# Performance work log

Hardware: AMD Instinct MI355X
Metric: run time of the kernel (lower is better)

The kernel has to match this reference:

```python
"""Hybrid autoregressive decoder trunk: DEPTH post-norm (DeepNorm) layers.
Each layer has two sub-layers.
1. Gated parallel token-mixing sub-layer. Three branches read the same input through one combined input projection:
   (A) dilated sliding-window causal attention with (window, dilation) head groups (128,1), (512,4) and (2048,16), plus a shared T5 relative-position bias; per-head outputs of the groups are combined weighted by their softmax denominators.
   (B) chunked causal gMLP spatial gating.
   (C) S5 complex-diagonal state-space layer followed by a GLU.
   Each branch output is projected to D_MODEL, the branches are merged by per-channel sigmoid gates computed from the input, and one output projection follows.
2. SwiGLU FFN sub-layer.
Each sub-layer ends with x <- LayerNorm(alpha * x + sublayer(x)).
Input x: (BATCH, SEQ, D_MODEL) float32. Output: (BATCH, SEQ, D_MODEL).
"""
import math
import jax
import jax.numpy as jnp
from jax import lax
import numpy as np

D_MODEL = 2048
BATCH = 8
SEQ = 4096
DEPTH = 4

ATT_PATTERNS = ((128, 1), (512, 4), (2048, 16))
N_GROUPS_A = len(ATT_PATTERNS)
HEADS_PER_GROUP = 8
HEAD_DIM = 64
N_HEADS_A = N_GROUPS_A * HEADS_PER_GROUP
QKV_WIDTH_A = N_HEADS_A * HEAD_DIM
WIDTH_A = HEADS_PER_GROUP * HEAD_DIM
ATT_BLOCK = 128
N_REL_BUCKETS = 32
REL_MAX_DIST = 2048
NEG_INF = -1e30
CHUNK = 128
WIDTH_B = 768
N_GROUPS_B = 6
GROUP_B = WIDTH_B // N_GROUPS_B
WIDTH_C = 768
SSM_GROUP = 16
N_GROUPS_C = WIDTH_C // SSM_GROUP
SSM_STATE = 64
DT_MIN = 1e-3
DT_MAX = 1e-1
N_BRANCH = 3
D_FF = -(-8 * D_MODEL // (3 * 256)) * 256
ALPHA = (2 * DEPTH) ** 0.25
BETA = (8 * DEPTH) ** -0.25
IN_SPLIT = (QKV_WIDTH_A, QKV_WIDTH_A, QKV_WIDTH_A, 2 * WIDTH_B, WIDTH_C, N_BRANCH * D_MODEL)
IN_COLS = sum(IN_SPLIT)


def _layer_norm(x, g, b, eps=1e-5):
    xf = x.astype(jnp.float32)
    mu = jnp.mean(xf, axis=-1, keepdims=True)
    var = jnp.mean(jnp.square(xf - mu), axis=-1, keepdims=True)
    return ((xf - mu) * lax.rsqrt(var + eps) * g + b).astype(x.dtype)


def _t5_bucket(dist):
    max_exact = N_REL_BUCKETS // 2
    d = np.maximum(dist, 1).astype(np.float32)
    scale = (N_REL_BUCKETS - max_exact) / math.log(REL_MAX_DIST / max_exact)
    large = max_exact + (np.log(d / max_exact) * scale).astype(np.int32)
    large = np.minimum(large, N_REL_BUCKETS - 1)
    return np.where(dist < max_exact, dist, large).astype(np.int32)


def _band_steps():
    i = np.arange(ATT_BLOCK)[:, None]
    kk = np.arange(2 * ATT_BLOCK)[None, :]
    return ATT_BLOCK + i - kk


def _group_rel_bias(rel_bias, g, dilation):
    bucket = _t5_bucket(np.maximum(_band_steps(), 0) * dilation)
    cols = rel_bias[:, g * HEADS_PER_GROUP:(g + 1) * HEADS_PER_GROUP]
    return jnp.transpose(cols[bucket], (2, 0, 1)).astype(jnp.float32)


def _dilated_window_attention(q, k, v, bias, dilation, n_steps):
    '''Causal attention of position t over t - dilation*j, j = 0..n_steps.
    q, k, v: (B, S, H, hd). Returns o (B, S, H, hd) float32 and log-denominator (B, S, H).'''
    bsz, s, h, hd = q.shape
    L = s // dilation
    nb = -(-L // ATT_BLOCK)
    lp = nb * ATT_BLOCK

    def to_streams(t):
        t = t.reshape(bsz, L, dilation, h, hd).transpose(0, 2, 1, 3, 4)
        return jnp.pad(t, ((0, 0), (0, 0), (0, lp - L), (0, 0), (0, 0)))

    def to_band(t):
        t = jnp.pad(t, ((0, 0), (0, 0), (ATT_BLOCK, 0), (0, 0), (0, 0)))
        t = t.reshape(bsz, dilation, nb + 1, ATT_BLOCK, h, hd)
        return jnp.concatenate([t[:, :, :-1], t[:, :, 1:]], axis=3)

    qb = to_streams(q).reshape(bsz, dilation, nb, ATT_BLOCK, h, hd)
    kb = to_band(to_streams(k))
    vb = to_band(to_streams(v))
    steps = _band_steps()
    key_idx = (np.arange(nb)[:, None] - 1) * ATT_BLOCK + np.arange(2 * ATT_BLOCK)[None, :]
    mask = ((steps >= 0) & (steps <= n_steps))[None, None] & (key_idx >= 0)[:, None, None, :]
    logits = jnp.einsum('brnqhd,brnkhd->brnhqk', qb, kb, preferred_element_type=jnp.float32)
    logits = jnp.where(mask, logits * (hd ** -0.5) + bias, NEG_INF)
    m = jnp.max(logits, axis=-1, keepdims=True)
    p = jnp.exp(logits - m)
    den = jnp.sum(p, axis=-1, keepdims=True)
    o = jnp.einsum('brnhqk,brnkhd->brnqhd', p, vb.astype(jnp.float32)) / jnp.swapaxes(den, 3, 4)
    lse = jnp.swapaxes((m + jnp.log(den))[..., 0], 3, 4)
    o = o.reshape(bsz, dilation, lp, h, hd)[:, :, :L].transpose(0, 2, 1, 3, 4).reshape(bsz, s, h, hd)
    lse = lse.reshape(bsz, dilation, lp, h)[:, :, :L].transpose(0, 2, 1, 3).reshape(bsz, s, h)
    return o, lse


def _spatial_gating(z, ln_g, ln_b, w_s, b_s):
    '''z: (B, S, 2*WIDTH_B) after GELU. Returns u * (W_s LN(v) + b) within causal 128-chunks.'''
    bsz, s, _ = z.shape
    u, v = jnp.split(z, 2, axis=-1)
    v = _layer_norm(v, ln_g, ln_b)
    vc = v.reshape(bsz, s // CHUNK, CHUNK, N_GROUPS_B, GROUP_B)
    w = jnp.tril(w_s)
    mixed = jnp.einsum('gts,bnsgc->bntgc', w, vc) + jnp.transpose(b_s)[:, :, None]
    return u * mixed.reshape(bsz, s, WIDTH_B)


def _ssm_combine(e1, e2):
    a1r, a1i, b1r, b1i = e1
    a2r, a2i, b2r, b2i = e2
    return (a2r * a1r - a2i * a1i,
            a2r * a1i + a2i * a1r,
            a2r * b1r - a2i * b1i + b2r,
            a2r * b1i + a2i * b1r + b2i)


def _s5(u, lam_re, lam_im, log_dt, b_re, b_im, c_re, c_im, d_skip):
    '''u: (B, S, WIDTH_C). Per group g: x_t = Abar x_{t-1} + Bbar u_t; y_t = Re(C x_t) + D u_t.'''
    bsz, s, _ = u.shape
    f32 = jnp.float32
    uf = u.astype(f32)
    ug = uf.reshape(bsz, s, N_GROUPS_C, SSM_GROUP)
    lr = lam_re.astype(f32)
    li = lam_im.astype(f32)
    dt = jnp.exp(log_dt.astype(f32))[:, None]
    mag = jnp.exp(lr * dt)
    ab_re = mag * jnp.cos(li * dt)
    ab_im = mag * jnp.sin(li * dt)
    nrm = lr * lr + li * li
    cr = ((ab_re - 1.0) * lr + ab_im * li) / nrm
    ci = (ab_im * lr - (ab_re - 1.0) * li) / nrm
    bb_re = cr[..., None] * b_re - ci[..., None] * b_im
    bb_im = cr[..., None] * b_im + ci[..., None] * b_re
    bu_re = jnp.einsum('bsgh,gph->bsgp', ug, bb_re.astype(f32))
    bu_im = jnp.einsum('bsgh,gph->bsgp', ug, bb_im.astype(f32))
    a_re = jnp.broadcast_to(ab_re[None, None], (1, s, N_GROUPS_C, SSM_STATE))
    a_im = jnp.broadcast_to(ab_im[None, None], (1, s, N_GROUPS_C, SSM_STATE))
    _, _, xr, xi = lax.associative_scan(_ssm_combine, (a_re, a_im, bu_re, bu_im), axis=1)
    y = (jnp.einsum('bsgp,ghp->bsgh', xr, c_re.astype(f32))
         - jnp.einsum('bsgp,ghp->bsgh', xi, c_im.astype(f32)))
    return y.reshape(bsz, s, WIDTH_C) + d_skip.astype(f32) * uf


def setup_inputs(seed: int = 0) -> dict:
    key = jax.random.key(seed)
    ks = iter(jax.random.split(key, 32))
    nrm = lambda shape, scale: jax.random.normal(next(ks), shape, jnp.float32) * scale
    gain = lambda shape: 1.0 + nrm(shape, 0.02)
    n_idx = jnp.arange(SSM_STATE, dtype=jnp.float32)
    return {
        'x': nrm((BATCH, SEQ, D_MODEL), 1.0),
        'w_in': nrm((DEPTH, D_MODEL, IN_COLS), D_MODEL ** -0.5),
        'b_in': nrm((DEPTH, IN_COLS), 0.02),
        'rel_bias': nrm((N_REL_BUCKETS, N_HEADS_A), 0.1),
        'sgu_ln_g': gain((DEPTH, WIDTH_B)),
        'sgu_ln_b': nrm((DEPTH, WIDTH_B), 0.02),
        'w_s': nrm((DEPTH, N_GROUPS_B, CHUNK, CHUNK), CHUNK ** -0.5),
        'b_s': gain((DEPTH, N_GROUPS_B, CHUNK)),
        'lam_re': -0.5 + nrm((DEPTH, N_GROUPS_C, SSM_STATE), 0.01),
        'lam_im': math.pi * n_idx + nrm((DEPTH, N_GROUPS_C, SSM_STATE), 0.01),
        'log_dt': jax.random.uniform(next(ks), (DEPTH, N_GROUPS_C), jnp.float32,
                                     minval=math.log(DT_MIN), maxval=math.log(DT_MAX)),
        'b_re': nrm((DEPTH, N_GROUPS_C, SSM_STATE, SSM_GROUP), (2 * SSM_GROUP) ** -0.5),
        'b_im': nrm((DEPTH, N_GROUPS_C, SSM_STATE, SSM_GROUP), (2 * SSM_GROUP) ** -0.5),
        'c_re': nrm((DEPTH, N_GROUPS_C, SSM_GROUP, SSM_STATE), SSM_STATE ** -0.5),
        'c_im': nrm((DEPTH, N_GROUPS_C, SSM_GROUP, SSM_STATE), SSM_STATE ** -0.5),
        'd_skip': nrm((DEPTH, WIDTH_C), 1.0),
        'w_glu': nrm((DEPTH, WIDTH_C, WIDTH_C), WIDTH_C ** -0.5),
        'b_glu': nrm((DEPTH, WIDTH_C), 0.02),
        'w_pa': nrm((DEPTH, WIDTH_A, D_MODEL), WIDTH_A ** -0.5),
        'w_pb': nrm((DEPTH, WIDTH_B, D_MODEL), WIDTH_B ** -0.5),
        'w_pc': nrm((DEPTH, WIDTH_C, D_MODEL), WIDTH_C ** -0.5),
        'w_o': nrm((DEPTH, D_MODEL, D_MODEL), BETA * D_MODEL ** -0.5),
        'ln1_g': gain((DEPTH, D_MODEL)),
        'ln1_b': nrm((DEPTH, D_MODEL), 0.02),
        'w_ffn_in': nrm((DEPTH, D_MODEL, 2 * D_FF), D_MODEL ** -0.5),
        'w_ffn_out': nrm((DEPTH, D_FF, D_MODEL), BETA * D_FF ** -0.5),
        'ln2_g': gain((DEPTH, D_MODEL)),
        'ln2_b': nrm((DEPTH, D_MODEL), 0.02),
    }


def reference(x, w_in, b_in, rel_bias, sgu_ln_g, sgu_ln_b, w_s, b_s, lam_re, lam_im, log_dt,
              b_re, b_im, c_re, c_im, d_skip, w_glu, b_glu, w_pa, w_pb, w_pc, w_o,
              ln1_g, ln1_b, w_ffn_in, w_ffn_out, ln2_g, ln2_b):
    dt = x.dtype
    bsz, s, _ = x.shape
    offs = np.cumsum(IN_SPLIT)[:-1].tolist()
    group_bias = [_group_rel_bias(rel_bias, g, dil) for g, (_, dil) in enumerate(ATT_PATTERNS)]
    for l in range(DEPTH):
        proj = x @ w_in[l] + b_in[l]
        q, k, v, zb, uc, gl = jnp.split(proj, offs, axis=-1)
        q = q.reshape(bsz, s, N_HEADS_A, HEAD_DIM)
        k = k.reshape(bsz, s, N_HEADS_A, HEAD_DIM)
        v = v.reshape(bsz, s, N_HEADS_A, HEAD_DIM)
        outs, lses = [], []
        for g, (window, dil) in enumerate(ATT_PATTERNS):
            sl = slice(g * HEADS_PER_GROUP, (g + 1) * HEADS_PER_GROUP)
            o_g, lse_g = _dilated_window_attention(q[:, :, sl], k[:, :, sl], v[:, :, sl],
                                                   group_bias[g], dil, window // dil)
            outs.append(o_g)
            lses.append(lse_g)
        wts = jax.nn.softmax(jnp.stack(lses, axis=0), axis=0)
        ya = jnp.sum(wts[..., None] * jnp.stack(outs, axis=0), axis=0)
        ya = ya.reshape(bsz, s, WIDTH_A).astype(dt)
        yb = _spatial_gating(jax.nn.gelu(zb), sgu_ln_g[l], sgu_ln_b[l], w_s[l], b_s[l]).astype(dt)
        yc = jax.nn.gelu(_s5(uc, lam_re[l], lam_im[l], log_dt[l], b_re[l], b_im[l],
                             c_re[l], c_im[l], d_skip[l]))
        yc = (yc * jax.nn.sigmoid(yc @ w_glu[l] + b_glu[l])).astype(dt)
        gates = jax.nn.sigmoid(gl.reshape(bsz, s, N_BRANCH, D_MODEL))
        merged = (gates[:, :, 0] * (ya @ w_pa[l]) + gates[:, :, 1] * (yb @ w_pb[l])
                  + gates[:, :, 2] * (yc @ w_pc[l]))
        x = _layer_norm(ALPHA * x + merged @ w_o[l], ln1_g[l], ln1_b[l]).astype(dt)
        gate_f, up = jnp.split(x @ w_ffn_in[l], 2, axis=-1)
        f = (jax.nn.silu(gate_f) * up) @ w_ffn_out[l]
        x = _layer_norm(ALPHA * x + f, ln2_g[l], ln2_b[l]).astype(dt)
    return x
```

## Files before the change

kernel.hip:

```cpp
#include <hip/hip_runtime.h>
#include <cstdio>
#include <cstdint>

#ifndef MK_MULTI
#define MK_MULTI 0
#endif

#ifndef MK_REPEAT
#define MK_REPEAT (-1)
#endif
#define REP(tag) for (int rep_ = 0; rep_ < ((MK_REPEAT) == (tag) ? 2 : 1); ++rep_)
#define GAS __attribute__((address_space(1)))
#define LAS __attribute__((address_space(3)))
typedef unsigned short bf16_t;
typedef short bf16x8 __attribute__((ext_vector_type(8)));
typedef float f32x4 __attribute__((ext_vector_type(4)));
typedef float f32x2 __attribute__((ext_vector_type(2)));
typedef float f32x16 __attribute__((ext_vector_type(16)));
typedef unsigned u32x4 __attribute__((ext_vector_type(4)));
typedef unsigned u32x2 __attribute__((ext_vector_type(2)));

constexpr int DM = 2048, BATCH = 8, SEQ = 4096, DEPTH = 4, MTOK = BATCH * SEQ;
constexpr int NCOLS_IN = 13056, DFF = 5632;
constexpr float ALPHA = 1.681792830507429f;
constexpr float LN_EPS = 1e-5f;
constexpr float LOG2E = 1.4426950408889634f, LN2 = 0.6931471805599453f;
constexpr int NPH = 14;

__device__ const unsigned char T5B[3][129] = {
 {0,1,2,3,4,5,6,7,8,9,10,11,12,13,14,15,16,16,16,16,16,16,17,17,17,17,17,17,17,17,18,18,18,18,18,18,18,18,18,18,19,19,19,19,19,19,19,19,19,19,19,19,19,19,20,20,20,20,20,20,20,20,20,20,20,20,20,20,20,20,20,20,20,21,21,21,21,21,21,21,21,21,21,21,21,21,21,21,21,21,21,21,21,21,21,21,21,21,21,22,22,22,22,22,22,22,22,22,22,22,22,22,22,22,22,22,22,22,22,22,22,22,22,22,22,22,22,22,22},
 {0,4,8,12,16,16,17,17,18,18,19,19,19,19,20,20,20,20,20,21,21,21,21,21,21,22,22,22,22,22,22,22,22,22,23,23,23,23,23,23,23,23,23,23,23,23,24,24,24,24,24,24,24,24,24,24,24,24,24,24,24,24,25,25,25,25,25,25,25,25,25,25,25,25,25,25,25,25,25,25,25,25,25,26,26,26,26,26,26,26,26,26,26,26,26,26,26,26,26,26,26,26,26,26,26,26,26,26,26,26,26,26,26,27,27,27,27,27,27,27,27,27,27,27,27,27,27,27,27},
 {0,16,18,19,20,21,21,22,22,23,23,23,24,24,24,24,25,25,25,25,25,26,26,26,26,26,26,26,26,27,27,27,27,27,27,27,27,27,27,28,28,28,28,28,28,28,28,28,28,28,28,28,29,29,29,29,29,29,29,29,29,29,29,29,29,29,29,29,29,29,30,30,30,30,30,30,30,30,30,30,30,30,30,30,30,30,30,30,30,30,30,30,30,30,30,31,31,31,31,31,31,31,31,31,31,31,31,31,31,31,31,31,31,31,31,31,31,31,31,31,31,31,31,31,31,31,31,31,31}};

typedef __bf16 bf16x2_t __attribute__((ext_vector_type(2)));
__device__ __forceinline__ unsigned cvt_pk_bf16(float lo, float hi) { const f32x2 v = {lo, hi}; return __builtin_bit_cast(unsigned, __builtin_convertvector(v, bf16x2_t)); }
__device__ __forceinline__ float bf_lo(unsigned w) { return __uint_as_float(w << 16); }
__device__ __forceinline__ float bf_hi(unsigned w) { return __uint_as_float(w & 0xffff0000u); }
__device__ __forceinline__ float fast_sigmoid(float x) { return __builtin_amdgcn_rcpf(1.0f + __builtin_amdgcn_exp2f(-LOG2E * x)); }
__device__ __forceinline__ float gelu_tanh(float x) {
    const float u = x * (1.0f + 0.044715f * x * x);
    return x * __builtin_amdgcn_rcpf(1.0f + __builtin_amdgcn_exp2f(-2.0f * 0.7978845608028654f * LOG2E * u));
}
__device__ __forceinline__ float silu(float x) { return x * fast_sigmoid(x); }
__device__ __forceinline__ void unpack8(const u32x4 w, float (&f)[8]) {
    f[0] = bf_lo(w.x); f[1] = bf_hi(w.x); f[2] = bf_lo(w.y); f[3] = bf_hi(w.y); f[4] = bf_lo(w.z); f[5] = bf_hi(w.z); f[6] = bf_lo(w.w); f[7] = bf_hi(w.w);
}
__device__ __forceinline__ u32x4 pack8(const float (&f)[8]) {
    u32x4 w; w.x = cvt_pk_bf16(f[0], f[1]); w.y = cvt_pk_bf16(f[2], f[3]); w.z = cvt_pk_bf16(f[4], f[5]); w.w = cvt_pk_bf16(f[6], f[7]); return w;
}
__device__ __forceinline__ float shfl_xor_l(float v, int o, int lane) { return __int_as_float(__builtin_amdgcn_ds_bpermute((lane ^ o) << 2, __float_as_int(v))); }
__device__ __forceinline__ float wave_sum(float v, int lane) {
#pragma unroll
    for (int o = 1; o < 64; o <<= 1) v += shfl_xor_l(v, o, lane);
    return v;
}

namespace pg8 {
constexpr int BM = 256, BK = 64, HALF = 128, HTB = HALF * BK * 2, STAGE_BYTES = 8 * HTB, NXCD = 8, WGM = 8;
__host__ __device__ __forceinline__ int lds_byte(int r, int c) { const int st = (r >> 4) * 2 + (c >> 5), rr = r & 15, cc = c & 31, ob = rr * 64 + cc * 2; return st * 1024 + (ob ^ (((ob >> 9) & 1) << 5)); }
__host__ __device__ __forceinline__ void stage_rc(int b, int& R, int& C) { const int st = b / 1024, sb = b % 1024, swz = sb ^ (((sb >> 9) & 1) << 5); R = (st >> 1) * 16 + swz / 64; C = (st & 1) * 32 + (swz % 64) / 2; }
__host__ __device__ __forceinline__ int perm32(int rho) { const int n = rho >> 4, i = rho & 15; return 8 * (i >> 2) + 4 * n + (i & 3); }

struct Unit { int pm, pn, g; };
struct OpDesc { unsigned rs, ks; int cshift; unsigned cstride; };
__device__ __forceinline__ OpDesc dense_op(int K) { OpDesc d; d.rs = (unsigned)K * 2u; d.ks = 128u; d.cshift = 6; d.cstride = 0u; return d; }
__device__ __forceinline__ unsigned op_off(const OpDesc& d, int R, int C) { return (unsigned)R * d.rs + (unsigned)(C >> d.cshift) * d.cstride + (unsigned)(C & ((1 << d.cshift) - 1)) * 2u; }

template <class Epi, class Sched>
__device__ __forceinline__ void gemm_phase(const int tid_in, LAS unsigned char* lds, const int K, const OpDesc dA, const OpDesc dB, const Sched& S, const Epi& E) {
    int tid = tid_in; asm volatile("" : "+v"(tid));
    const int wid = __builtin_amdgcn_readfirstlane(tid >> 6), lane = tid & 63, wr = wid >> 2, wc = wid & 3, fr = lane & 15, fq = lane >> 4;
    const int nt = K / BK;
    unsigned voffA[2], voffB[2];
#pragma unroll
    for (int i = 0; i < 2; ++i) { int R, C; stage_rc(tid * 16 + i * 8192, R, C); const int Rb = Epi::PERM ? ((R & ~31) + perm32(R & 31)) : R;
        voffA[i] = op_off(dA, R, C); voffB[i] = op_off(dB, Rb, C); }
    const size_t kstepA = dA.ks, kstepB = dB.ks;
    const size_t hstepA = (size_t)HALF * dA.rs, hstepB = (size_t)HALF * dB.rs;
    const unsigned ldsw = (unsigned)wid * 1024u;
    const int aoff = lds_byte(wr * 64 + fr, fq * 8), boff = lds_byte(wc * 32 + fr, fq * 8);
#define PG8_SA(b, h) (((b) * 2 + (h)) * HTB)
#define PG8_SB(b, h) ((4 + (b) * 2 + (h)) * HTB)
#define PG8_STAGE(bufoff, gbase, voff) do { _Pragma("unroll") for (int _i = 0; _i < 2; ++_i) \
        __builtin_amdgcn_global_load_lds((const unsigned*)((const char*)(gbase) + (voff)[_i]), (LAS unsigned*)(lds + (bufoff) + ldsw + _i * 8192), 16, 0, 0); } while (0)
#define PG8_LDA(dst, b, h) do { _Pragma("unroll") for (int m = 0; m < 4; ++m) _Pragma("unroll") for (int k = 0; k < 2; ++k) dst[m][k] = *(const LAS bf16x8*)(lds + PG8_SA(b, h) + aoff + m * 2048 + k * 1024); } while (0)
#define PG8_LDB(dst, b, h) do { _Pragma("unroll") for (int n = 0; n < 2; ++n) _Pragma("unroll") for (int k = 0; k < 2; ++k) dst[n][k] = *(const LAS bf16x8*)(lds + PG8_SB(b, h) + boff + n * 2048 + k * 1024); } while (0)
#define PG8_MMA(ai, bj, At, Bt) do { __builtin_amdgcn_s_setprio(1); _Pragma("unroll") for (int m = 0; m < 4; ++m) _Pragma("unroll") for (int n = 0; n < 2; ++n) _Pragma("unroll") for (int k = 0; k < 2; ++k) \
        acc[ai][bj][m][n] = __builtin_amdgcn_mfma_f32_16x16x32_bf16(Bt[n][k], At[m][k], acc[ai][bj][m][n], 0, 0, 0); __builtin_amdgcn_s_setprio(0); } while (0)
#define PG8_WAIT_V(n) asm volatile("s_waitcnt vmcnt(" #n ")" ::: "memory")
#define PG8_WAIT_L(n) asm volatile("s_waitcnt lgkmcnt(" #n ")" ::: "memory")
#define PG8_BAR __builtin_amdgcn_s_barrier()
#define PG8_SCHED __builtin_amdgcn_sched_barrier(0)
    Unit cur, nxt; int ui = 0;
    if (!S.next(0, cur)) return;
    f32x4 acc[2][2][4][2];
#pragma unroll
    for (int a = 0; a < 2; ++a)
#pragma unroll
        for (int b = 0; b < 2; ++b)
#pragma unroll
            for (int m = 0; m < 4; ++m)
#pragma unroll
                for (int n = 0; n < 2; ++n) acc[a][b][m][n] = (f32x4){0.f, 0.f, 0.f, 0.f};
    bf16x8 At[4][2], B0[2][2], B1[2][2];
    const char* cA = S.pA(cur); const char* cB = S.pB(cur);
    PG8_STAGE(PG8_SB(0, 0), cB, voffB); PG8_STAGE(PG8_SB(0, 1), cB + hstepB, voffB); PG8_STAGE(PG8_SA(0, 0), cA, voffA); PG8_STAGE(PG8_SA(0, 1), cA + hstepA, voffA);
    if (wr == 1) PG8_BAR;
    PG8_WAIT_V(2); PG8_BAR;
    PG8_STAGE(PG8_SB(1, 0), cB + kstepB, voffB); PG8_STAGE(PG8_SA(1, 0), cA + kstepA, voffA); PG8_STAGE(PG8_SB(1, 1), cB + hstepB + kstepB, voffB);
    PG8_WAIT_V(6); PG8_BAR;
    for (;;) {
        const bool has_next = S.next(ui + 1, nxt);
        const char* nA = has_next ? S.pA(nxt) : cA; const char* nB = has_next ? S.pB(nxt) : cB;
        for (int t = 0; t < nt; t += 2) {
            const bool last = (t == nt - 2);
            const char* a1 = cA + (size_t)(t + 1) * kstepA;
            const char* a2 = last ? nA : cA + (size_t)(t + 2) * kstepA; const char* b2 = last ? nB : cB + (size_t)(t + 2) * kstepB;
            const char* a3 = a2 + kstepA; const char* b3 = b2 + kstepB;
            PG8_LDB(B0, 0, 0); PG8_LDB(B1, 0, 1); PG8_SCHED; PG8_LDA(At, 0, 0); PG8_STAGE(PG8_SA(1, 1), a1 + hstepA, voffA);
            PG8_WAIT_V(8); PG8_WAIT_L(0); PG8_BAR; PG8_MMA(0, 0, At, B0); PG8_MMA(0, 1, At, B1); PG8_BAR; PG8_SCHED;
            PG8_LDA(At, 0, 1); PG8_STAGE(PG8_SB(0, 0), b2, voffB); PG8_STAGE(PG8_SB(0, 1), b2 + hstepB, voffB); PG8_STAGE(PG8_SA(0, 0), a2, voffA);
            PG8_WAIT_V(8); PG8_WAIT_L(0); PG8_BAR; PG8_MMA(1, 0, At, B0); PG8_MMA(1, 1, At, B1); PG8_BAR; PG8_SCHED;
            PG8_LDB(B0, 1, 0); PG8_LDB(B1, 1, 1); PG8_SCHED; PG8_LDA(At, 1, 0); PG8_STAGE(PG8_SA(0, 1), a2 + hstepA, voffA);
            PG8_WAIT_V(8); PG8_WAIT_L(0); PG8_BAR; PG8_MMA(0, 0, At, B0); PG8_MMA(0, 1, At, B1); PG8_BAR; PG8_SCHED;
            PG8_LDA(At, 1, 1); PG8_STAGE(PG8_SB(1, 0), b3, voffB); PG8_STAGE(PG8_SB(1, 1), b3 + hstepB, voffB); PG8_STAGE(PG8_SA(1, 0), a3, voffA);
            PG8_WAIT_V(8); PG8_WAIT_L(0); PG8_BAR; PG8_MMA(1, 0, At, B0); PG8_MMA(1, 1, At, B1); PG8_BAR; PG8_SCHED;
        }
        if (wr == 0) PG8_BAR;
        E(acc, cur, wr, wc, fr, fq);
        if (!has_next) break;
#pragma unroll
        for (int a = 0; a < 2; ++a)
#pragma unroll
            for (int b = 0; b < 2; ++b)
#pragma unroll
                for (int m = 0; m < 4; ++m)
#pragma unroll
                    for (int n = 0; n < 2; ++n) acc[a][b][m][n] = (f32x4){0.f, 0.f, 0.f, 0.f};
        cur = nxt; cA = nA; cB = nB; ++ui;
        if (wr == 1) PG8_BAR;
    }
    PG8_WAIT_V(0);
    PG8_BAR;
#undef PG8_SA
#undef PG8_SB
#undef PG8_STAGE
#undef PG8_LDA
#undef PG8_LDB
#undef PG8_MMA
#undef PG8_WAIT_V
#undef PG8_WAIT_L
#undef PG8_BAR
#undef PG8_SCHED
}

struct DenseSched {
    int nM, nN, nwg, G, c; const char* A; const char* B; size_t tA, tB;
    __device__ void init(const void* A_, const void* B_, int M, int N, int K, int G_, int c_) { nM = M / BM; nN = N / BM; nwg = nM * nN; G = G_; c = c_; A = (const char*)A_; B = (const char*)B_; tA = (size_t)BM * K * 2; tB = tA; }
    __device__ bool next(int i, Unit& u) const {
        const long L = (long)i * G + c; if (L >= nwg) return false;
        int wgid = (int)L; { const int q = nwg / NXCD, r = nwg % NXCD, xcd = wgid % NXCD, off = wgid / NXCD; wgid = (xcd < r ? xcd * (q + 1) : r * (q + 1) + (xcd - r) * q) + off; }
        const int nig = WGM * nN, gid = wgid / nig, fm = gid * WGM, gsz = (nM - fm) < WGM ? (nM - fm) : WGM;
        u.pm = fm + ((wgid % nig) % gsz); u.pn = (wgid % nig) / gsz; u.g = 0; return true;
    }
    __device__ __forceinline__ const char* pA(const Unit& u) const { return A + (size_t)u.pm * tA; }
    __device__ __forceinline__ const char* pB(const Unit& u) const { return B + (size_t)u.pn * tB; }
};
struct SwapSched {
    int nM, nwg, G, c, dil; const char* W; const char* X;
    __device__ bool next(int i, Unit& u) const { const int L = i * G + c; if (L >= nwg) return false; u.pm = L % nM; u.pn = L / nM; u.g = 0; return true; }
    __device__ __forceinline__ const char* pA(const Unit& u) const { return W + (size_t)u.pm * (256 * DM * 2); }
    __device__ __forceinline__ const char* pB(const Unit& u) const {
        const int b = u.pn >> 4, o = (u.pn & 15) * 256, Ls = SEQ / dil, cc = o / Ls, m0 = o % Ls;
        return X + (size_t)(b * SEQ + m0 * dil + cc) * (DM * 2);
    }
};
struct GroupSched {
    int nM, nN, nwg, G, c; const char* A; const char* B; size_t gA, tA, gB, tB;
    __device__ bool next(int i, Unit& u) const { const int L = i * G + c; if (L >= nwg) return false; const int per = nM * nN; u.g = L / per; const int r = L % per; u.pm = r % nM; u.pn = r / nM; return true; }
    __device__ __forceinline__ const char* pA(const Unit& u) const { return A + (size_t)u.g * gA + (size_t)u.pm * tA; }
    __device__ __forceinline__ const char* pB(const Unit& u) const { return B + (size_t)u.g * gB + (size_t)u.pn * tB; }
};
}
using pg8::Unit;

constexpr size_t MiB = 1u << 20;
constexpr size_t WS_CTL = 0, CTL_ZERO_BYTES = 1 * MiB;
constexpr size_t WS_WIN  = 1 * MiB;
constexpr size_t WS_WGLU = WS_WIN + (size_t)NCOLS_IN * DM * 2;
constexpr size_t WS_WPA  = WS_WGLU + 768 * 768 * 2;
constexpr size_t WS_WPB  = WS_WPA + 2048 * 512 * 2;
constexpr size_t WS_WPC  = WS_WPB + 2048 * 768 * 2;
constexpr size_t WS_WO   = WS_WPC + 2048 * 768 * 2;
constexpr size_t WS_WFF1 = WS_WO + (size_t)DM * DM * 2;
constexpr size_t WS_WFF2 = WS_WFF1 + (size_t)2 * DFF * DM * 2;
constexpr size_t WS_MISC = WS_WFF2 + (size_t)DM * DFF * 2;
constexpr size_t MS_BIASR = 0;
constexpr size_t MS_WTRIL = 64 * 1024;
constexpr size_t MS_KJ    = MS_WTRIL + 6 * 128 * 128 * 2;
constexpr size_t MS_END   = MS_KJ + 48 * 64 * 256 * 4;
constexpr size_t WS_S5BT = ((WS_MISC + MS_END + MiB - 1) / MiB) * MiB;
constexpr size_t WS_S5QM = WS_S5BT + (size_t)(48 * 1152 + 128) * 1024 * 2;
constexpr size_t WS_XB   = ((WS_S5QM + (size_t)48 * 1024 * 256 * 2 + MiB - 1) / MiB) * MiB;
constexpr size_t WS_Q    = WS_XB + (size_t)MTOK * DM * 2;
constexpr size_t WS_K    = WS_Q + (size_t)MTOK * 1536 * 2;
constexpr size_t WS_MERGED = WS_Q;
constexpr size_t WS_VT   = WS_K + (size_t)MTOK * 1536 * 2;
constexpr size_t WS_VGT  = WS_VT + (size_t)1536 * MTOK * 2;
constexpr size_t WS_U    = WS_VGT + (size_t)768 * MTOK * 2;
constexpr size_t WS_UC   = WS_U + (size_t)MTOK * 768 * 2;
constexpr size_t WS_GATES = WS_UC + (size_t)MTOK * 768 * 2;
constexpr size_t WS_H    = WS_GATES;
constexpr size_t WS_LSE  = WS_GATES + (size_t)MTOK * 6144 * 2;
constexpr size_t WS_YA   = WS_LSE + (size_t)MTOK * 24 * 4;
constexpr size_t WS_YB   = WS_YA + (size_t)MTOK * 512 * 2;
constexpr size_t WS_YC   = WS_YB + (size_t)MTOK * 768 * 2;
constexpr size_t WS_YC2  = WS_YC + (size_t)MTOK * 768 * 2;
constexpr size_t WS_YI   = WS_YC2 + (size_t)MTOK * 768 * 2;
constexpr size_t WS_E    = WS_YI + (size_t)MTOK * 768 * 2;
constexpr size_t WS_XIN  = WS_E + (size_t)512 * 48 * 128 * 4;
constexpr size_t WS_TAB  = WS_XIN + (size_t)48 * 512 * 256 * 2;
constexpr size_t TAB_PW = 0, TAB_BB = 48 * 64 * 65 * 8, TAB_LAYER = TAB_BB + 48 * 64 * 16 * 8;
constexpr size_t WS_END  = WS_TAB + DEPTH * TAB_LAYER;
static_assert(WS_H + (size_t)MTOK * DFF * 2 <= WS_LSE, "h overlay fits in the gates");
static_assert(WS_MERGED + (size_t)MTOK * DM * 2 <= WS_VT, "merged overlay fits in q|k");

constexpr int CW_TMO = 0, CW_BAR = 4096;
constexpr int RING_OFF = 0, RING_BYTES = 131072, LDSCTL_OFF = RING_BYTES, MISC_OFF = LDSCTL_OFF + 320, LDS_BYTES = 147456;
constexpr int NWAVES = 8;

#define XB_TMO      128
#define XB_XCNT(j)  (256  + 64 * (j))
#define XB_XSUB(j)  (1280 + 64 * (j))
#define XB_XGEN(j)  (2304 + 64 * (j))
#define XB_TOP      3328
#define XB_TOPGEN   3392
#define XCD_BAR_WORDS 3456
#define XB_SPIN_CAP (1u << 18)
__device__ __forceinline__ unsigned xb_ld(unsigned* p)              { return __hip_atomic_load(p, __ATOMIC_RELAXED, __HIP_MEMORY_SCOPE_AGENT); }
__device__ __forceinline__ unsigned xb_add(unsigned* p, unsigned v) { return __hip_atomic_fetch_add(p, v, __ATOMIC_RELAXED, __HIP_MEMORY_SCOPE_AGENT); }
__device__ __forceinline__ unsigned xb_xcc_id() { return (unsigned)__builtin_amdgcn_s_getreg((3 << 11) | 20) & 0xFu; }
#define XB_SPIN(cond, bar) do { unsigned _sp = 0; while (cond) { __builtin_amdgcn_s_sleep(1); \
    if ((++_sp & 255u) == 0u) { if (xb_ld(&(bar)[XB_TMO])) break; if (_sp > XB_SPIN_CAP) { atomicAdd(&(bar)[XB_TMO], 1u); break; } } } } while (0)
struct XcdBarrier { unsigned* bar; unsigned x; volatile LAS unsigned* st; };
__device__ __forceinline__ XcdBarrier xcd_barrier_post(unsigned* bar, volatile LAS unsigned* st) {
    XcdBarrier b; b.bar = bar; b.x = xb_xcc_id(); b.st = st;
    if (threadIdx.x == 0) (void)xb_add(&bar[XB_XCNT(b.x)], 1u);
    return b;
}
__device__ __forceinline__ void xcd_barrier_complete(unsigned* bar, unsigned x, unsigned& nloc, unsigned& nx) {
    const unsigned G = gridDim.x * gridDim.y * gridDim.z;
    unsigned sum, cnt, mine, sp = 0u;
    for (;;) {
        sum = 0u; cnt = 0u; mine = 0u;
#pragma unroll
        for (unsigned j = 0; j < 16; ++j) { const unsigned c = xb_ld(&bar[XB_XCNT(j)]); sum += c; cnt += (c > 0u) ? 1u : 0u; mine = (j == x) ? c : mine; }
        if (sum == G) break;
        __builtin_amdgcn_s_sleep(1);
        if ((++sp & 255u) == 0u) { if (xb_ld(&bar[XB_TMO])) break; if (sp > XB_SPIN_CAP) { atomicAdd(&bar[XB_TMO], 1u); break; } }
    }
    nloc = mine > 0u ? mine : 1u; nx = cnt > 0u ? cnt : 1u;
}
__device__ __forceinline__ void xcd_barrier(const XcdBarrier& b, const bool leader  ) {
    asm volatile("s_waitcnt vmcnt(0)" ::: "memory");
    __syncthreads();
    if (leader) {
        unsigned* bar = b.bar;
        __builtin_amdgcn_s_waitcnt(0);
        unsigned nloc = b.st[0], nx = b.st[1];
        if (nloc == 0u) { xcd_barrier_complete(bar, b.x, nloc, nx); b.st[0] = nloc; b.st[1] = nx; }
        const unsigned old = xb_add(&bar[XB_XSUB(b.x)], 1u);
        const unsigned gen = old / nloc;
        if (old + 1u == (gen + 1u) * nloc) {
            __builtin_amdgcn_fence(__ATOMIC_RELEASE, "agent");
            asm volatile("s_waitcnt vmcnt(0)" ::: "memory");
            const unsigned og = xb_add(&bar[XB_TOP], 1u);
            const unsigned tg = og / nx;
            if (og + 1u == (tg + 1u) * nx) xb_add(&bar[XB_TOPGEN], 1u);
            else XB_SPIN(xb_ld(&bar[XB_TOPGEN]) == tg, bar);
            __builtin_amdgcn_fence(__ATOMIC_ACQUIRE, "agent");
            xb_add(&bar[XB_XGEN(b.x)], 1u);
            asm volatile("s_waitcnt vmcnt(0)" ::: "memory");
        } else {
            XB_SPIN(xb_ld(&bar[XB_XGEN(b.x)]) == gen, bar);
            __builtin_amdgcn_fence(__ATOMIC_ACQUIRE, "agent");
            asm volatile("s_waitcnt vmcnt(0)" ::: "memory");
        }
    }
    __syncthreads();
}

struct Args {
    const float* in[28];
    float* out; unsigned char* ws;
    int ph_lo, ph_hi;
};
enum { I_X = 0, I_WIN, I_BIN, I_REL, I_SLNG, I_SLNB, I_WS, I_BS, I_LRE, I_LIM, I_LDT, I_BRE, I_BIM, I_CRE, I_CIM, I_DSK, I_WGLU, I_BGLU, I_WPA, I_WPB, I_WPC, I_WO,
       I_LN1G, I_LN1B, I_WFF1, I_WFF2, I_LN2G, I_LN2B };

typedef const __attribute__((address_space(4))) unsigned char* kptr_t;
#define KIN(kp, i)  ((const float*)(const GAS float*)(*(const float* const __attribute__((address_space(4)))*)((kp) + 8 * (i))))
#define KOUT(kp)    ((float*)(GAS float*)(*(float* const __attribute__((address_space(4)))*)((kp) + 224)))
#define KWS(kp)     ((unsigned char*)(GAS unsigned char*)(*(unsigned char* const __attribute__((address_space(4)))*)((kp) + 232)))
static_assert(sizeof(Args) == 248, "Args layout");

#define EPI_ROWS_BEGIN  _Pragma("unroll") for (int ai = 0; ai < 2; ++ai) _Pragma("unroll") for (int m = 0; m < 4; ++m) { const int rl = ai * 128 + wr * 64 + m * 16 + fr;
#define EPI_ROWS_END    asm volatile("" ::: "memory"); }
#define EPI_LOADV(v, ai, bj, m) float v[8]; { const f32x4 a0 = acc[ai][bj][m][0], a1 = acc[ai][bj][m][1]; v[0] = a0[0]; v[1] = a0[1]; v[2] = a0[2]; v[3] = a0[3]; v[4] = a1[0]; v[5] = a1[1]; v[6] = a1[2]; v[7] = a1[3]; }

struct EpiInProj {
    static constexpr bool PERM = true;
    bf16_t *Q, *Kb, *U, *UC, *G; const float* bias;
    template <int MODE> __device__ __forceinline__ void run(const f32x4 (&acc)[2][2][4][2], bf16_t* base, int ld, int row0, int colt, int bcol0, int wr, int wc, int fr, int fq) const {
        f32x4 bv[2][2];
#pragma unroll
        for (int bj = 0; bj < 2; ++bj)
#pragma unroll
            for (int n = 0; n < 2; ++n) bv[bj][n] = *(const f32x4*)(bias + bcol0 + bj * 128 + 4 * n);
        EPI_ROWS_BEGIN
            bf16_t* rowp = base + (size_t)(row0 + rl) * ld + colt + wc * 32 + 8 * fq;
#pragma unroll
            for (int bj = 0; bj < 2; ++bj) { EPI_LOADV(v, ai, bj, m)
#pragma unroll
                for (int j = 0; j < 8; ++j) { float x = v[j] + bv[bj][j >> 2][j & 3];
                    if (MODE == 0) x *= 0.125f * LOG2E; else if (MODE == 2) x = gelu_tanh(x); else if (MODE == 3) x = fast_sigmoid(x);
                    v[j] = x; }
                *(u32x4*)(rowp + bj * 128) = pack8(v); }
        EPI_ROWS_END
    }
    __device__ __forceinline__ void operator()(const f32x4 (&acc)[2][2][4][2], const Unit& u, int wr, int wc, int fr, int fq) const {
        const int pn = u.pn, row0 = u.pm * 256, bcol0 = pn * 256 + wc * 32 + 8 * fq;
        if (pn < 6) run<0>(acc, Q, 1536, row0, pn * 256, bcol0, wr, wc, fr, fq);
        else if (pn < 12) run<1>(acc, Kb, 1536, row0, (pn - 6) * 256, bcol0, wr, wc, fr, fq);
        else if (pn < 15) run<2>(acc, U, 768, row0, (pn - 12) * 256, bcol0, wr, wc, fr, fq);
        else if (pn < 18) run<1>(acc, UC, 768, row0, (pn - 15) * 256, bcol0, wr, wc, fr, fq);
        else run<3>(acc, G, 6144, row0, (pn - 18) * 256, bcol0, wr, wc, fr, fq);
    }
};
struct EpiSwap {
    static constexpr bool PERM = true;
    bf16_t *VT, *VGT; const float* bias; int nvt;
    __device__ __forceinline__ void operator()(const f32x4 (&acc)[2][2][4][2], const Unit& u, int wr, int wc, int fr, int fq) const {
        const bool isv = u.pm < nvt;
        bf16_t* base = isv ? VT + (size_t)u.pm * 256 * MTOK : VGT + (size_t)(u.pm - nvt) * 256 * MTOK;
        const int col0 = u.pn * 256 + wc * 32 + 8 * fq;
        EPI_ROWS_BEGIN
            const float bs = bias[u.pm * 256 + rl];
            bf16_t* rowp = base + (size_t)rl * MTOK + col0;
#pragma unroll
            for (int bj = 0; bj < 2; ++bj) { EPI_LOADV(v, ai, bj, m)
#pragma unroll
                for (int j = 0; j < 8; ++j) { const float x = v[j] + bs; v[j] = isv ? x : gelu_tanh(x); }
                *(u32x4*)(rowp + bj * 128) = pack8(v); }
        EPI_ROWS_END
    }
};
struct EpiS5A {
    static constexpr bool PERM = true;
    bf16_t* YI; float* E;
    __device__ __forceinline__ void operator()(const f32x4 (&acc)[2][2][4][2], const Unit& u, int wr, int wc, int fr, int fq) const {
        const int n0 = u.pm * 256, g = u.g;
        if (u.pn < 4) {
            EPI_ROWS_BEGIN
#pragma unroll
                for (int bj = 0; bj < 2; ++bj) { EPI_LOADV(v, ai, bj, m)
                    const int col = u.pn * 256 + bj * 128 + wc * 32 + 8 * fq, t = col >> 4, h0 = col & 15;
                    *(u32x4*)(YI + ((size_t)(n0 + rl) * 64 + t) * 768 + g * 16 + h0) = pack8(v); }
            EPI_ROWS_END
        } else {
            EPI_ROWS_BEGIN
                { const int col = wc * 32 + 8 * fq; float* p = E + ((size_t)(n0 + rl) * 48 + g) * 128 + col;
                  *(f32x4*)p = acc[ai][0][m][0]; *(f32x4*)(p + 4) = acc[ai][0][m][1]; }
            EPI_ROWS_END
        }
    }
};
struct EpiS5B {
    static constexpr bool PERM = true;
    const bf16_t* YI; const bf16_t* UC; const float* dsk; bf16_t* YC;
    __device__ __forceinline__ void operator()(const f32x4 (&acc)[2][2][4][2], const Unit& u, int wr, int wc, int fr, int fq) const {
        const int n0 = u.pm * 256, g = u.g;
        EPI_ROWS_BEGIN
#pragma unroll
            for (int bj = 0; bj < 2; ++bj) { EPI_LOADV(v, ai, bj, m)
                const int col = u.pn * 256 + bj * 128 + wc * 32 + 8 * fq, t = col >> 4, h0 = col & 15;
                const size_t off = ((size_t)(n0 + rl) * 64 + t) * 768 + g * 16 + h0;
                float yi[8], uu[8]; unpack8(*(const u32x4*)(YI + off), yi); unpack8(*(const u32x4*)(UC + off), uu);
                const f32x4 d0 = *(const f32x4*)(dsk + g * 16 + h0), d1 = *(const f32x4*)(dsk + g * 16 + h0 + 4);
#pragma unroll
                for (int j = 0; j < 8; ++j) v[j] = gelu_tanh(v[j] + yi[j] + (j < 4 ? d0[j & 3] : d1[j & 3]) * uu[j]);
                *(u32x4*)(YC + off) = pack8(v); }
        EPI_ROWS_END
    }
};
struct EpiGlu {
    static constexpr bool PERM = true;
    const bf16_t* YC; const float* bias; bf16_t* YC2;
    __device__ __forceinline__ void operator()(const f32x4 (&acc)[2][2][4][2], const Unit& u, int wr, int wc, int fr, int fq) const {
        const int col0 = u.pn * 256 + wc * 32 + 8 * fq;
        EPI_ROWS_BEGIN
#pragma unroll
            for (int bj = 0; bj < 2; ++bj) { EPI_LOADV(v, ai, bj, m)
                const int col = col0 + bj * 128; const size_t off = (size_t)(u.pm * 256 + rl) * 768 + col;
                float y[8]; unpack8(*(const u32x4*)(YC + off), y);
                const f32x4 b0 = *(const f32x4*)(bias + col), b1 = *(const f32x4*)(bias + col + 4);
#pragma unroll
                for (int j = 0; j < 8; ++j) v[j] = y[j] * fast_sigmoid(v[j] + (j < 4 ? b0[j & 3] : b1[j & 3]));
                *(u32x4*)(YC2 + off) = pack8(v); }
        EPI_ROWS_END
    }
};
template <bool ACCUM> struct EpiMerge {
    static constexpr bool PERM = true;
    const bf16_t* G; bf16_t* O;
    __device__ __forceinline__ void operator()(const f32x4 (&acc)[2][2][4][2], const Unit& u, int wr, int wc, int fr, int fq) const {
        const int col0 = u.pn * 256 + wc * 32 + 8 * fq;
        EPI_ROWS_BEGIN
#pragma unroll
            for (int bj = 0; bj < 2; ++bj) { EPI_LOADV(v, ai, bj, m)
                const int col = col0 + bj * 128; const size_t r = (size_t)(u.pm * 256 + rl);
                float gt[8]; unpack8(*(const u32x4*)(G + r * 6144 + col), gt);
                bf16_t* op = O + r * 2048 + col;
                if (ACCUM) { float pv[8]; unpack8(*(const u32x4*)op, pv);
#pragma unroll
                    for (int j = 0; j < 8; ++j) v[j] = pv[j] + gt[j] * v[j]; }
                else {
#pragma unroll
                    for (int j = 0; j < 8; ++j) v[j] = gt[j] * v[j]; }
                *(u32x4*)op = pack8(v); }
        EPI_ROWS_END
    }
};
struct EpiResid {
    static constexpr bool PERM = false;
    const float* xres; float* out;
    __device__ __forceinline__ void operator()(const f32x4 (&acc)[2][2][4][2], const Unit& u, int wr, int wc, int fr, int fq) const {
        const int col0 = u.pn * 256 + wc * 32 + 4 * fq;
        EPI_ROWS_BEGIN
            const size_t off = (size_t)(u.pm * 256 + rl) * DM + col0;
#pragma unroll
            for (int bj = 0; bj < 2; ++bj)
#pragma unroll
                for (int n = 0; n < 2; ++n) { const f32x4 xr = *(const f32x4*)(xres + off + bj * 128 + n * 16); *(f32x4*)(out + off + bj * 128 + n * 16) = xr * ALPHA + acc[ai][bj][m][n]; }
        EPI_ROWS_END
    }
};
struct EpiSwiglu {
    static constexpr bool PERM = true;
    bf16_t* H;
    __device__ __forceinline__ void operator()(const f32x4 (&acc)[2][2][4][2], const Unit& u, int wr, int wc, int fr, int fq) const {
        const int col0 = u.pn * 128 + wc * 32 + 8 * fq;
        EPI_ROWS_BEGIN
            { EPI_LOADV(gv, ai, 0, m) EPI_LOADV(uv, ai, 1, m)
#pragma unroll
              for (int j = 0; j < 8; ++j) gv[j] = silu(gv[j]) * uv[j];
              *(u32x4*)(H + (size_t)(u.pm * 256 + rl) * DFF + col0) = pack8(gv); }
        EPI_ROWS_END
    }
};

struct Frame {
    LAS unsigned char* lds;
    int tid, lane, wave, vcu, G;
};

__device__ __forceinline__ void transpose_item(const float* W, int K, int N, bf16_t* WT, int k0, int n0s, int n0d, LAS float* scr, int lane) {
#pragma unroll 8
    for (int i = 0; i < 32; ++i) { const int kk = 2 * i + (lane >> 5); scr[kk * 33 + (lane & 31)] = W[(size_t)(k0 + kk) * N + n0s + (lane & 31)]; }
    asm volatile("s_waitcnt lgkmcnt(0)" ::: "memory");
    const int c = lane & 7;
#pragma unroll
    for (int j = 0; j < 4; ++j) { const int n = (lane >> 3) + 8 * j; const LAS float* s = scr + (8 * c) * 33 + n;
        u32x4 o; o.x = cvt_pk_bf16(s[0 * 33], s[1 * 33]); o.y = cvt_pk_bf16(s[2 * 33], s[3 * 33]); o.z = cvt_pk_bf16(s[4 * 33], s[5 * 33]); o.w = cvt_pk_bf16(s[6 * 33], s[7 * 33]);
        *(u32x4*)(WT + (size_t)(n0d + n) * K + k0 + 8 * c) = o; }
    asm volatile("s_waitcnt lgkmcnt(0)" ::: "memory");
}
__device__ __forceinline__ int inproj_src_col(int d) {
    if (d < 3072) return d;
    if (d < 3840) return 4608 + (d - 3072);
    if (d < 4608) return 6144 + (d - 3840);
    if (d < 10752) return 6912 + (d - 4608);
    if (d < 11264) return 3072 + (d - 10752);
    if (d < 12032) return 5376 + (d - 11264);
    return 3072 + 512 + (d - 12032);
}
__device__ __forceinline__ int ff1_src_col(int d) { const int pn = d >> 8, w = d & 255; return (w < 128) ? (128 * pn + w) : (DFF + 128 * pn + (w - 128)); }

__device__ __forceinline__ void phase_convert(const Frame& F, kptr_t kp, int l) {
    unsigned char* ws = KWS(kp);
    LAS float* scr = (LAS float*)(F.lds + RING_OFF + F.wave * 16384);
    const int gw = F.vcu * NWAVES + F.wave, NGW = F.G * NWAVES;
    constexpr int I_IN = (DM / 64) * (NCOLS_IN / 32), I_GLU = (768 / 64) * (768 / 32), I_PA = (512 / 64) * (DM / 32), I_PB = (768 / 64) * (DM / 32), I_O = (DM / 64) * (DM / 32),
                  I_F1 = (DM / 64) * (2 * DFF / 32), I_F2 = (DFF / 64) * (DM / 32);
    constexpr int NITEMS = I_IN + I_GLU + I_PA + 2 * I_PB + I_O + I_F1 + I_F2;
    for (int it = gw; it < NITEMS; it += NGW) {
        int r = it;
        if (r < I_IN) { const int nb = NCOLS_IN / 32, kb = r / nb, n0d = (r % nb) * 32; transpose_item(KIN(kp, I_WIN) + (size_t)l * DM * NCOLS_IN, DM, NCOLS_IN, (bf16_t*)(ws + WS_WIN), kb * 64, inproj_src_col(n0d), n0d, scr, F.lane); continue; } r -= I_IN;
        if (r < I_GLU) { const int nb = 768 / 32, kb = r / nb, n0 = (r % nb) * 32; transpose_item(KIN(kp, I_WGLU) + (size_t)l * 768 * 768, 768, 768, (bf16_t*)(ws + WS_WGLU), kb * 64, n0, n0, scr, F.lane); continue; } r -= I_GLU;
        if (r < I_PA) { const int nb = DM / 32, kb = r / nb, n0 = (r % nb) * 32; transpose_item(KIN(kp, I_WPA) + (size_t)l * 512 * DM, 512, DM, (bf16_t*)(ws + WS_WPA), kb * 64, n0, n0, scr, F.lane); continue; } r -= I_PA;
        if (r < I_PB) { const int nb = DM / 32, kb = r / nb, n0 = (r % nb) * 32; transpose_item(KIN(kp, I_WPB) + (size_t)l * 768 * DM, 768, DM, (bf16_t*)(ws + WS_WPB), kb * 64, n0, n0, scr, F.lane); continue; } r -= I_PB;
        if (r < I_PB) { const int nb = DM / 32, kb = r / nb, n0 = (r % nb) * 32; transpose_item(KIN(kp, I_WPC) + (size_t)l * 768 * DM, 768, DM, (bf16_t*)(ws + WS_WPC), kb * 64, n0, n0, scr, F.lane); continue; } r -= I_PB;
        if (r < I_O) { const int nb = DM / 32, kb = r / nb, n0 = (r % nb) * 32; transpose_item(KIN(kp, I_WO) + (size_t)l * DM * DM, DM, DM, (bf16_t*)(ws + WS_WO), kb * 64, n0, n0, scr, F.lane); continue; } r -= I_O;
        if (r < I_F1) { const int nb = 2 * DFF / 32, kb = r / nb, n0d = (r % nb) * 32; transpose_item(KIN(kp, I_WFF1) + (size_t)l * DM * 2 * DFF, DM, 2 * DFF, (bf16_t*)(ws + WS_WFF1), kb * 64, ff1_src_col(n0d), n0d, scr, F.lane); continue; } r -= I_F1;
        { const int nb = DM / 32, kb = r / nb, n0 = (r % nb) * 32; transpose_item(KIN(kp, I_WFF2) + (size_t)l * DFF * DM, DFF, DM, (bf16_t*)(ws + WS_WFF2), kb * 64, n0, n0, scr, F.lane); }
    }
    const int gt = F.vcu * 512 + F.tid, NGT = F.G * 512;
    if (l == 0) {
        const f32x4* x4 = (const f32x4*)KIN(kp, I_X); u32x2* o = (u32x2*)(ws + WS_XB);
        for (size_t i = gt; i < (size_t)MTOK * DM / 4; i += NGT) { const f32x4 v = x4[i]; u32x2 w; w.x = cvt_pk_bf16(v[0], v[1]); w.y = cvt_pk_bf16(v[2], v[3]); o[i] = w; }
    }
    { float* br = (float*)(ws + WS_MISC + MS_BIASR); const float* b = KIN(kp, I_BIN) + (size_t)l * NCOLS_IN;
      for (int i = gt; i < NCOLS_IN; i += NGT) br[i] = b[inproj_src_col(i)]; }
    { bf16_t* wt = (bf16_t*)(ws + WS_MISC + MS_WTRIL); const float* w = KIN(kp, I_WS) + (size_t)l * 6 * 128 * 128;
      for (int i = gt; i < 6 * 128 * 128 / 2; i += NGT) { const int e = 2 * i, t = (e >> 7) & 127, s = e & 127; const float w0 = (s <= t) ? w[e] : 0.f, w1 = (s + 1 <= t) ? w[e + 1] : 0.f; ((unsigned*)wt)[i] = cvt_pk_bf16(w0, w1); } }
}
__device__ __forceinline__ void phase_tables(const Frame& F, kptr_t kp) {
    unsigned char* ws = KWS(kp);
    const int gt0 = F.vcu * 512 + F.tid;
    if (gt0 < DEPTH * 48 * 64) {
        const int l = gt0 / 3072, gt = gt0 % 3072;
        const int g = gt >> 6;
        const double dt = exp((double)KIN(kp, I_LDT)[l * 48 + g]);
        const double lr = (double)KIN(kp, I_LRE)[(size_t)l * 3072 + gt], li = (double)KIN(kp, I_LIM)[(size_t)l * 3072 + gt];
        const double mag = exp(lr * dt), ang = li * dt;
        const double abr = mag * cos(ang), abi = mag * sin(ang);
        const double nrm = lr * lr + li * li;
        const double cr = ((abr - 1.0) * lr + abi * li) / nrm, ci = (abi * lr - (abr - 1.0) * li) / nrm;
        f32x2* BB = (f32x2*)(ws + WS_TAB + (size_t)l * TAB_LAYER + TAB_BB) + (size_t)gt * 16;
        const float* bre = KIN(kp, I_BRE) + ((size_t)l * 3072 + gt) * 16; const float* bim = KIN(kp, I_BIM) + ((size_t)l * 3072 + gt) * 16;
        for (int h = 0; h < 16; ++h) { const double br_ = bre[h], bi_ = bim[h]; BB[h] = (f32x2){(float)(cr * br_ - ci * bi_), (float)(cr * bi_ + ci * br_)}; }
        f32x2* PW = (f32x2*)(ws + WS_TAB + (size_t)l * TAB_LAYER + TAB_PW) + (size_t)gt * 65;
        double pr = 1.0, pi = 0.0;
        for (int j = 0; j <= 64; ++j) { PW[j] = (f32x2){(float)pr, (float)pi}; const double nr = pr * abr - pi * abi, ni = pr * abi + pi * abr; pr = nr; pi = ni; }
    }
}
__device__ __forceinline__ void phase_kj(const Frame& F, kptr_t kp, int l) {
    unsigned char* ws = KWS(kp);
    const int gt = F.vcu * 512 + F.tid, NGT = F.G * 512;
    const f32x2* PW = (const f32x2*)(ws + WS_TAB + (size_t)l * TAB_LAYER + TAB_PW); const f32x2* BB = (const f32x2*)(ws + WS_TAB + (size_t)l * TAB_LAYER + TAB_BB);
    const float* cre = KIN(kp, I_CRE) + (size_t)l * 48 * 16 * 64; const float* cim = KIN(kp, I_CIM) + (size_t)l * 48 * 16 * 64;
    float* KJ = (float*)(ws + WS_MISC + MS_KJ);
    for (int i = gt; i < 48 * 64 * 256; i += NGT) {
        const int h = i & 15, hp = (i >> 4) & 15, j = (i >> 8) & 63, g = i >> 14;
        float s = 0.f;
        for (int p = 0; p < 64; ++p) {
            const float c_r = cre[(g * 16 + hp) * 64 + p], c_i = cim[(g * 16 + hp) * 64 + p];
            const f32x2 pw = PW[(size_t)(g * 64 + p) * 65 + j], bb = BB[(size_t)(g * 64 + p) * 16 + h];
            const float wr_ = c_r * pw.x - c_i * pw.y, wi_ = c_r * pw.y + c_i * pw.x;
            s += wr_ * bb.x - wi_ * bb.y;
        }
        KJ[i] = s;
    }
}
__device__ __forceinline__ void phase_s5mats(const Frame& F, kptr_t kp, int l) {
    unsigned char* ws = KWS(kp);
    const int gt = F.vcu * 512 + F.tid, NGT = F.G * 512;
    const f32x2* PW = (const f32x2*)(ws + WS_TAB + (size_t)l * TAB_LAYER + TAB_PW); const f32x2* BB = (const f32x2*)(ws + WS_TAB + (size_t)l * TAB_LAYER + TAB_BB);
    const float* KJ = (const float*)(ws + WS_MISC + MS_KJ);
    bf16_t* BT = (bf16_t*)(ws + WS_S5BT);
    for (int i = gt; i < 48 * 1152 * 128; i += NGT) {
        const int ch = i & 127, row = (i >> 7) % 1152, g = (i >> 7) / 1152;
        const int k0 = ch * 8, s = k0 >> 4, h0 = k0 & 15;
        float v[8];
        if (row < 1024) {
            const int t = row >> 4, hp = row & 15;
            if (s <= t) { const float* kq = KJ + (((size_t)g * 64 + (t - s)) * 16 + hp) * 16 + h0; const f32x4 k0v = *(const f32x4*)kq, k1v = *(const f32x4*)(kq + 4);
                v[0] = k0v[0]; v[1] = k0v[1]; v[2] = k0v[2]; v[3] = k0v[3]; v[4] = k1v[0]; v[5] = k1v[1]; v[6] = k1v[2]; v[7] = k1v[3]; }
            else {
#pragma unroll
                for (int j = 0; j < 8; ++j) v[j] = 0.f; }
        } else {
            const int r2 = row - 1024, ri = r2 >> 6, p = r2 & 63;
            const f32x2 pw = PW[(size_t)(g * 64 + p) * 65 + (63 - s)];
#pragma unroll
            for (int j = 0; j < 8; ++j) { const f32x2 bb = BB[(size_t)(g * 64 + p) * 16 + h0 + j]; v[j] = ri ? (pw.x * bb.y + pw.y * bb.x) : (pw.x * bb.x - pw.y * bb.y); }
        }
        *(u32x4*)(BT + ((size_t)g * 1152 + row) * 1024 + k0) = pack8(v);
    }
    const float* cre = KIN(kp, I_CRE) + (size_t)l * 48 * 16 * 64; const float* cim = KIN(kp, I_CIM) + (size_t)l * 48 * 16 * 64;
    bf16_t* QM = (bf16_t*)(ws + WS_S5QM);
    for (int i = gt; i < 48 * 1024 * 32; i += NGT) {
        const int ch = i & 31, row = (i >> 5) & 1023, g = i >> 15;
        const int t = row >> 4, hp = row & 15, k0 = ch * 8;
        float v[8];
        if (k0 < 128) {
            const int ri = k0 >> 6, p0 = k0 & 63;
#pragma unroll
            for (int j = 0; j < 8; ++j) { const int p = p0 + j; const float c_r = cre[(g * 16 + hp) * 64 + p], c_i = cim[(g * 16 + hp) * 64 + p]; const f32x2 pw = PW[(size_t)(g * 64 + p) * 65 + t + 1];
                v[j] = ri ? -(c_r * pw.y + c_i * pw.x) : (c_r * pw.x - c_i * pw.y); }
        } else {
#pragma unroll
            for (int j = 0; j < 8; ++j) v[j] = 0.f;
        }
        *(u32x4*)(QM + ((size_t)g * 1024 + row) * 256 + k0) = pack8(v);
    }
}

constexpr int ATT_KROW = 144, ATT_VROW = 776;
constexpr int ATT_K_OFF = 0, ATT_V_OFF = 384 * ATT_KROW, ATT_TAB_OFF = ATT_V_OFF + 64 * ATT_VROW;
static_assert(ATT_TAB_OFF + 24 * 192 * 4 <= RING_BYTES, "attention LDS map");
__device__ __forceinline__ void phase_attention(const Frame& F, kptr_t kp, const bool dry) {
    unsigned char* ws = KWS(kp);
    LAS unsigned char* lk = F.lds + RING_OFF + ATT_K_OFF; LAS unsigned char* lv = F.lds + RING_OFF + ATT_V_OFF;
    LAS float* tab = (LAS float*)(F.lds + RING_OFF + ATT_TAB_OFF);
    const float* rel = KIN(kp, I_REL);
    for (int i = F.tid; i < 24 * 192; i += 512) { const int gh = i / 192, idx = i % 192, steps = idx - 31, g = gh >> 3;
        tab[i] = (steps >= 0 && steps <= 128) ? rel[(int)T5B[g][steps] * 24 + gh] * LOG2E : -1.0e30f; }
    bf16_t* Qb = (bf16_t*)(ws + WS_Q); const bf16_t* Kb = (const bf16_t*)(ws + WS_K); const bf16_t* VT = (const bf16_t*)(ws + WS_VT);
    const int lane = F.lane, q = lane & 31, hh = lane >> 5, w = F.wave;
    for (int u = F.vcu; u < 3072; u += F.G) {
        const int g = u >> 10, r = u & 1023, b = r >> 7, r2 = r & 127, h = r2 >> 4, blk8 = r2 & 15;
        const int dil = (g == 0) ? 1 : (g == 1 ? 4 : 16), Ls = SEQ / dil, nb8 = Ls / 256;
        const int c = blk8 / nb8, M0 = (blk8 % nb8) * 256, gh = g * 8 + h;
        const size_t tq = (size_t)b * SEQ + (size_t)(M0 + 32 * w + q) * dil + c;
        bf16_t* qrow = Qb + tq * 1536 + gh * 64;
        bf16x8 qf[4];
#pragma unroll
        for (int s = 0; s < 4; ++s) qf[s] = *(const bf16x8*)(qrow + s * 16 + hh * 8);
        { u32x4 kr[6], vr[6];
#pragma unroll
          for (int i = 0; i < 6; ++i) { const int idx = F.tid + 512 * i, row = idx >> 3, ch = idx & 7; int pos = M0 - 128 + row; pos = pos < 0 ? 0 : pos;
              kr[i] = *(const u32x4*)(Kb + ((size_t)b * SEQ + (size_t)pos * dil + c) * 1536 + gh * 64 + ch * 8); }
#pragma unroll
          for (int i = 0; i < 6; ++i) { const int idx = F.tid + 512 * i, dim = idx / 48, ch = idx % 48; int pos = M0 - 128 + ch * 8; pos = pos < 0 ? 0 : pos;
              vr[i] = *(const u32x4*)(VT + (size_t)(gh * 64 + dim) * MTOK + (size_t)b * SEQ + (size_t)c * Ls + pos); }
#pragma unroll
          for (int i = 0; i < 6; ++i) { const int idx = F.tid + 512 * i, row = idx >> 3, ch = idx & 7; *(LAS u32x4*)(lk + row * ATT_KROW + ch * 16) = kr[i]; }
#pragma unroll
          for (int i = 0; i < 6; ++i) { const int idx = F.tid + 512 * i, dim = idx / 48, ch = idx % 48; LAS unsigned char* d = lv + dim * ATT_VROW + ch * 16;
              *(LAS u32x2*)d = (u32x2){vr[i].x, vr[i].y}; *(LAS u32x2*)(d + 8) = (u32x2){vr[i].z, vr[i].w}; } }
        __syncthreads();
        const int jmin = (M0 == 0 && w < 4) ? 4 - w : 0;
        const LAS float* tb = tab + gh * 192;
        f32x16 sc[5];
        float mx = -3.0e38f;
#pragma unroll
        for (int j = 0; j < 5; ++j) {
            const LAS unsigned char* krow = lk + (32 * w + 32 * j + q) * ATT_KROW + hh * 16;
            f32x16 acc;
#pragma unroll
            for (int i = 0; i < 16; ++i) acc[i] = 0.f;
#pragma unroll
            for (int s = 0; s < 4; ++s) { const bf16x8 kf = *(const LAS bf16x8*)(krow + s * 32); acc = __builtin_amdgcn_mfma_f32_32x32x16_bf16(kf, qf[s], acc, 0, 0, 0); }
            const float tmask = (j < jmin) ? -1.0e30f : 0.f;
#pragma unroll
            for (int i = 0; i < 16; ++i) { const int ki = (i & 3) + 8 * (i >> 2) + 4 * hh; const float v = acc[i] + tb[159 + q - 32 * j - ki] + tmask; acc[i] = v; mx = fmaxf(mx, v); }
            sc[j] = acc;
        }
        mx = fmaxf(mx, shfl_xor_l(mx, 32, lane));
        float den = 0.f;
        f32x16 o0, o1;
#pragma unroll
        for (int i = 0; i < 16; ++i) { o0[i] = 0.f; o1[i] = 0.f; }
#pragma unroll
        for (int j = 0; j < 5; ++j) {
            float p[16];
#pragma unroll
            for (int i = 0; i < 16; ++i) { p[i] = __builtin_amdgcn_exp2f(sc[j][i] - mx); den += p[i]; }
#pragma unroll
            for (int s = 0; s < 2; ++s) {
                union { bf16x8 v; unsigned w4[4]; } pf;
#pragma unroll
                for (int e = 0; e < 4; ++e) pf.w4[e] = cvt_pk_bf16(p[8 * s + 2 * e], p[8 * s + 2 * e + 1]);
#pragma unroll
                for (int d = 0; d < 2; ++d) {
                    const LAS unsigned char* vrow = lv + (d * 32 + q) * ATT_VROW + (32 * w + 32 * j + 16 * s + 4 * hh) * 2;
                    union { bf16x8 v; u32x2 h2[2]; } vf;
                    vf.h2[0] = *(const LAS u32x2*)vrow; vf.h2[1] = *(const LAS u32x2*)(vrow + 16);
                    if (d == 0) o0 = __builtin_amdgcn_mfma_f32_32x32x16_bf16(vf.v, pf.v, o0, 0, 0, 0);
                    else        o1 = __builtin_amdgcn_mfma_f32_32x32x16_bf16(vf.v, pf.v, o1, 0, 0, 0);
                }
            }
        }
        den += shfl_xor_l(den, 32, lane);
        const float rden = 1.0f / den;
        bf16_t* orow = dry ? (bf16_t*)(ws + WS_YC) + tq * 1536 + gh * 64 : qrow;
#pragma unroll
        for (int d = 0; d < 2; ++d)
#pragma unroll
            for (int gq = 0; gq < 4; ++gq) { const f32x16& o = d ? o1 : o0; u32x2 wv; wv.x = cvt_pk_bf16(o[4 * gq] * rden, o[4 * gq + 1] * rden); wv.y = cvt_pk_bf16(o[4 * gq + 2] * rden, o[4 * gq + 3] * rden);
                *(u32x2*)(orow + d * 32 + 8 * gq + 4 * hh) = wv; }
        if (hh == 0 && !dry) ((float*)(ws + WS_LSE))[tq * 24 + gh] = (mx + __builtin_amdgcn_logf(den)) * LN2;
        __syncthreads();
    }
}

__device__ __forceinline__ void phase_gmlp(const Frame& F, kptr_t kp, int l) {
    unsigned char* ws = KWS(kp);
    LAS float* part = (LAS float*)(F.lds + RING_OFF);
    LAS f32x2* stat = (LAS f32x2*)(F.lds + RING_OFF + 32768);
    const bf16_t* VGT = (const bf16_t*)(ws + WS_VGT); const bf16_t* U = (const bf16_t*)(ws + WS_U); bf16_t* YB = (bf16_t*)(ws + WS_YB);
    const bf16_t* WT = (const bf16_t*)(ws + WS_MISC + MS_WTRIL);
    const float* lng = KIN(kp, I_SLNG) + l * 768; const float* lnb = KIN(kp, I_SLNB) + l * 768; const float* bs = KIN(kp, I_BS) + l * 768;
    const int lane = F.lane, q = lane & 31, hh = lane >> 5;
    for (int ck = F.vcu; ck < MTOK / 128; ck += F.G) {
        const size_t tok0 = (size_t)ck * 128;
        { const int t8 = (F.tid & 15) * 8, pt = F.tid >> 4; float sm[8], sq[8];
#pragma unroll
          for (int j = 0; j < 8; ++j) { sm[j] = 0.f; sq[j] = 0.f; }
#pragma unroll 6
          for (int i = 0; i < 24; ++i) { float v[8]; unpack8(*(const u32x4*)(VGT + (size_t)(pt * 24 + i) * MTOK + tok0 + t8), v);
#pragma unroll
              for (int j = 0; j < 8; ++j) { sm[j] += v[j]; sq[j] += v[j] * v[j]; } }
#pragma unroll
          for (int j = 0; j < 8; ++j) { part[(pt * 128 + t8 + j) * 2] = sm[j]; part[(pt * 128 + t8 + j) * 2 + 1] = sq[j]; } }
        __syncthreads();
        if (F.tid < 128) { float s = 0.f, s2 = 0.f;
#pragma unroll 8
            for (int pt = 0; pt < 32; ++pt) { s += part[(pt * 128 + F.tid) * 2]; s2 += part[(pt * 128 + F.tid) * 2 + 1]; }
            const float mean = s * (1.0f / 768.0f), var = fmaxf(s2 * (1.0f / 768.0f) - mean * mean, 0.f);
            stat[F.tid] = (f32x2){mean, 1.0f / sqrtf(var + LN_EPS)}; }
        __syncthreads();
        const int ct = F.wave & 3, tta = (F.wave >> 2) ? 1 : 0, ttb = (F.wave >> 2) ? 2 : 3;
        for (int g = 0; g < 6; ++g) {
            const int cch = g * 128 + ct * 32 + q;
            const float gg = lng[cch], gb = lnb[cch];
            const bf16_t* vrow = VGT + (size_t)cch * MTOK + tok0;
            const bf16_t* wa = WT + ((size_t)g * 128 + tta * 32 + q) * 128; const bf16_t* wb = WT + ((size_t)g * 128 + ttb * 32 + q) * 128;
            f32x16 ca, cb;
#pragma unroll
            for (int i = 0; i < 16; ++i) { ca[i] = 0.f; cb[i] = 0.f; }
#pragma unroll
            for (int ks = 0; ks < 8; ++ks) {
                const int s0 = 16 * ks + 8 * hh;
                float vv[8]; unpack8(*(const u32x4*)(vrow + s0), vv);
#pragma unroll
                for (int j = 0; j < 8; ++j) { const f32x2 st = stat[s0 + j]; vv[j] = (vv[j] - st.x) * st.y * gg + gb; }
                union { bf16x8 v; u32x4 w; } af; af.w = pack8(vv);
                const bf16x8 bfb = *(const bf16x8*)(wb + s0), bfa = *(const bf16x8*)(wa + s0);
                cb = __builtin_amdgcn_mfma_f32_32x32x16_bf16(af.v, bfb, cb, 0, 0, 0);
                ca = __builtin_amdgcn_mfma_f32_32x32x16_bf16(af.v, bfa, ca, 0, 0, 0);
            }
#pragma unroll
            for (int w2 = 0; w2 < 2; ++w2) {
                const int tt = w2 ? ttb : tta; const f32x16& cc = w2 ? cb : ca;
                const int t = tt * 32 + q; const float bsv = bs[g * 128 + t];
                const size_t rowoff = (tok0 + t) * 768 + g * 128 + ct * 32 + 4 * hh;
#pragma unroll
                for (int gq = 0; gq < 4; ++gq) { const u32x2 uw = *(const u32x2*)(U + rowoff + 8 * gq);
                    u32x2 w; w.x = cvt_pk_bf16(bf_lo(uw.x) * (cc[4 * gq] + bsv), bf_hi(uw.x) * (cc[4 * gq + 1] + bsv)); w.y = cvt_pk_bf16(bf_lo(uw.y) * (cc[4 * gq + 2] + bsv), bf_hi(uw.y) * (cc[4 * gq + 3] + bsv));
                    *(u32x2*)(YB + rowoff + 8 * gq) = w; }
            }
        }
        __syncthreads();
    }
}

__device__ __forceinline__ void phase_carry_combine(const Frame& F, kptr_t kp, int l) {
    unsigned char* ws = KWS(kp);
    const int gt = F.vcu * 512 + F.tid, NGT = F.G * 512;
    const f32x2* PW = (const f32x2*)(ws + WS_TAB + (size_t)l * TAB_LAYER + TAB_PW);
    const float* E = (const float*)(ws + WS_E); bf16_t* XIN = (bf16_t*)(ws + WS_XIN);
    for (int i = gt; i < BATCH * 48 * 64; i += NGT) {
        const int p = i & 63, g = (i >> 6) % 48, b = (i >> 6) / 48;
        const f32x2 aT = PW[(size_t)(g * 64 + p) * 65 + 64];
        float xr = 0.f, xi = 0.f;
        for (int c = 0; c < 64; ++c) {
            const int n = b * 64 + c;
            bf16_t* xo = XIN + ((size_t)g * 512 + n) * 256;
            xo[p] = (bf16_t)(cvt_pk_bf16(xr, 0.f) & 0xffffu); xo[64 + p] = (bf16_t)(cvt_pk_bf16(xi, 0.f) & 0xffffu); xo[128 + p] = 0; xo[192 + p] = 0;
            const float er = E[((size_t)n * 48 + g) * 128 + p], ei = E[((size_t)n * 48 + g) * 128 + 64 + p];
            const float nr = aT.x * xr - aT.y * xi + er, ni = aT.x * xi + aT.y * xr + ei; xr = nr; xi = ni;
        }
    }
    const bf16_t* O = (const bf16_t*)(ws + WS_Q); const float* LSE = (const float*)(ws + WS_LSE); bf16_t* YA = (bf16_t*)(ws + WS_YA);
    for (size_t i = gt; i < (size_t)MTOK * 64; i += NGT) {
        const size_t tok = i >> 6; const int h = (int)(i >> 3) & 7, ch = (int)i & 7;
        const float l0 = LSE[tok * 24 + h], l1 = LSE[tok * 24 + 8 + h], l2 = LSE[tok * 24 + 16 + h];
        const float mx = fmaxf(l0, fmaxf(l1, l2));
        float w0 = __builtin_amdgcn_exp2f((l0 - mx) * LOG2E), w1 = __builtin_amdgcn_exp2f((l1 - mx) * LOG2E), w2 = __builtin_amdgcn_exp2f((l2 - mx) * LOG2E);
        const float rs = 1.0f / (w0 + w1 + w2); w0 *= rs; w1 *= rs; w2 *= rs;
        float o0[8], o1[8], o2[8];
        unpack8(*(const u32x4*)(O + tok * 1536 + h * 64 + ch * 8), o0); unpack8(*(const u32x4*)(O + tok * 1536 + 512 + h * 64 + ch * 8), o1); unpack8(*(const u32x4*)(O + tok * 1536 + 1024 + h * 64 + ch * 8), o2);
#pragma unroll
        for (int j = 0; j < 8; ++j) o0[j] = w0 * o0[j] + w1 * o1[j] + w2 * o2[j];
        *(u32x4*)(YA + tok * 512 + h * 64 + ch * 8) = pack8(o0);
    }
}

__device__ __forceinline__ void phase_ln(const Frame& F, kptr_t kp, const float* gam, const float* bet, bool write_bf16) {
    const int gw = F.vcu * NWAVES + F.wave, NGW = F.G * NWAVES;
    bf16_t* XB = (bf16_t*)(KWS(kp) + WS_XB);
    for (int r = gw; r < MTOK; r += NGW) {
        f32x4* xr = (f32x4*)(KOUT(kp) + (size_t)r * DM) + F.lane;
        f32x4 v[8]; float s = 0.f;
#pragma unroll
        for (int j = 0; j < 8; ++j) { v[j] = xr[64 * j]; s += (v[j][0] + v[j][1]) + (v[j][2] + v[j][3]); }
        const float mean = wave_sum(s, F.lane) * (1.0f / DM); float s2 = 0.f;
#pragma unroll
        for (int j = 0; j < 8; ++j) { v[j] = v[j] - mean; s2 += (v[j][0] * v[j][0] + v[j][1] * v[j][1]) + (v[j][2] * v[j][2] + v[j][3] * v[j][3]); }
        const float rstd = 1.0f / sqrtf(wave_sum(s2, F.lane) * (1.0f / DM) + LN_EPS);
        u32x2* ob = (u32x2*)(XB + (size_t)r * DM) + F.lane;
#pragma unroll
        for (int j = 0; j < 8; ++j) { const f32x4 gg = *((const f32x4*)gam + F.lane + 64 * j), bb = *((const f32x4*)bet + F.lane + 64 * j);
            const f32x4 o = v[j] * rstd * gg + bb; xr[64 * j] = o;
            if (write_bf16) { u32x2 w; w.x = cvt_pk_bf16(o[0], o[1]); w.y = cvt_pk_bf16(o[2], o[3]); ob[64 * j] = w; } }
    }
}

__global__ void __launch_bounds__(NWAVES * 64, 2) mk_fwd(Args args) {
    extern __shared__ __attribute__((aligned(16))) unsigned char lds_raw[];
    LAS unsigned char* const lds = (LAS unsigned char*)lds_raw;
    int wave_s = __builtin_amdgcn_readfirstlane((int)threadIdx.x >> 6); asm volatile("" : "+s"(wave_s));
    for (int u = threadIdx.x; u < (LDS_BYTES - LDSCTL_OFF) / 4; u += NWAVES * 64) ((LAS unsigned*)(lds + LDSCTL_OFF))[u] = 0u;
    __syncthreads();
#if MK_MULTI
#define GRID_BAR() do {} while (0)
#else
    (void)xcd_barrier_post((unsigned*)(args.ws + WS_CTL) + CW_BAR, (volatile LAS unsigned*)(lds + MISC_OFF) + 8);
#define GRID_BAR() do { PH_REFRESH(); unsigned* bp_ = (unsigned*)(ws + WS_CTL) + CW_BAR; asm volatile("" : "+s"(bp_)); XcdBarrier b_; b_.bar = bp_; b_.x = xb_xcc_id(); b_.st = (volatile LAS unsigned*)(lds + MISC_OFF) + 8; xcd_barrier(b_, F.tid == 0); } while (0)
#endif
    const int lo = args.ph_lo, hi = args.ph_hi;
#define IN(k) (lo <= (k) && (k) < hi)
#define SEAM(k) do { if (IN((k) + 1)) GRID_BAR(); } while (0)
    LAS unsigned char* const ring = lds + RING_OFF;

#define PH_BEGIN() kptr_t kp = (kptr_t)__builtin_amdgcn_kernarg_segment_ptr(); asm volatile("" : "+s"(kp)); unsigned char* ws = KWS(kp); \
        int bx = (int)blockIdx.x; asm volatile("" : "+s"(bx)); unsigned wz_ = (unsigned)wave_s << 6; asm volatile("" : "+s"(wz_)); int tid_ = (int)__builtin_amdgcn_mbcnt_hi(~0u, __builtin_amdgcn_mbcnt_lo(~0u, wz_)); int G_ = (int)gridDim.x; asm volatile("" : "+s"(G_)); \
        Frame F; F.lds = lds; F.tid = tid_; F.lane = tid_ & 63; F.wave = wave_s; F.G = G_; F.vcu = (G_ % 8 == 0) ? (bx % 8) * (G_ / 8) + bx / 8 : bx;
#define PH_REFRESH() do { unsigned wz2_ = (unsigned)wave_s << 6; asm volatile("" : "+s"(wz2_)); F.tid = (int)__builtin_amdgcn_mbcnt_hi(~0u, __builtin_amdgcn_mbcnt_lo(~0u, wz2_)); F.lane = F.tid & 63; } while (0)
    if (IN(0)) { PH_BEGIN(); phase_tables(F, kp); SEAM(0); }
    for (int l = 0; l < DEPTH; ++l) {
        const int pb = 1 + l * NPH;
        if (IN(pb + 0)) { PH_BEGIN(); REP(0) phase_convert(F, kp, l); SEAM(pb + 0); }
        if (IN(pb + 1)) { PH_BEGIN(); phase_kj(F, kp, l); SEAM(pb + 1); }
        if (IN(pb + 2)) { PH_BEGIN(); phase_s5mats(F, kp, l); SEAM(pb + 2); }
        if (IN(pb + 3)) { PH_BEGIN(); REP(3) {
            const float* biasr = (const float*)(ws + WS_MISC + MS_BIASR);
            { pg8::DenseSched S; S.init(ws + WS_XB, ws + WS_WIN, MTOK, 10752, DM, F.G, bx);
              EpiInProj E{(bf16_t*)(ws + WS_Q), (bf16_t*)(ws + WS_K), (bf16_t*)(ws + WS_U), (bf16_t*)(ws + WS_UC), (bf16_t*)(ws + WS_GATES), biasr};
              pg8::gemm_phase(F.tid, ring, DM, pg8::dense_op(DM), pg8::dense_op(DM), S, E); }
            PH_REFRESH();
            { pg8::SwapSched S; S.nM = 5; S.nwg = 5 * 128; S.G = F.G; S.c = bx; S.dil = 1; S.W = (const char*)(ws + WS_WIN) + (size_t)10752 * DM * 2; S.X = (const char*)(ws + WS_XB);
              EpiSwap E{(bf16_t*)(ws + WS_VT), (bf16_t*)(ws + WS_VGT), biasr + 10752, 2};
              pg8::OpDesc dB = pg8::dense_op(DM);
              pg8::gemm_phase(F.tid, ring, DM, pg8::dense_op(DM), dB, S, E); }
            PH_REFRESH();
            { pg8::SwapSched S; S.nM = 2; S.nwg = 2 * 128; S.G = F.G; S.c = bx; S.dil = 4; S.W = (const char*)(ws + WS_WIN) + (size_t)12032 * DM * 2; S.X = (const char*)(ws + WS_XB);
              EpiSwap E{(bf16_t*)(ws + WS_VT) + (size_t)512 * MTOK, (bf16_t*)(ws + WS_VGT), biasr + 12032, 2};
              pg8::OpDesc dB = pg8::dense_op(DM); dB.rs = 4u * DM * 2u;
              pg8::gemm_phase(F.tid, ring, DM, pg8::dense_op(DM), dB, S, E); }
            PH_REFRESH();
            { pg8::SwapSched S; S.nM = 2; S.nwg = 2 * 128; S.G = F.G; S.c = bx; S.dil = 16; S.W = (const char*)(ws + WS_WIN) + (size_t)12544 * DM * 2; S.X = (const char*)(ws + WS_XB);
              EpiSwap E{(bf16_t*)(ws + WS_VT) + (size_t)1024 * MTOK, (bf16_t*)(ws + WS_VGT), biasr + 12544, 2};
              pg8::OpDesc dB = pg8::dense_op(DM); dB.rs = 16u * DM * 2u;
              pg8::gemm_phase(F.tid, ring, DM, pg8::dense_op(DM), dB, S, E); }
            PH_REFRESH(); }
            SEAM(pb + 3);
        }
        if (IN(pb + 4)) { PH_BEGIN();
            { pg8::GroupSched S; S.nM = 2; S.nN = 5; S.nwg = 480; S.G = F.G; S.c = bx;
              S.A = (const char*)(ws + WS_UC); S.gA = 32; S.tA = (size_t)256 * 49152 * 2;
              S.B = (const char*)(ws + WS_S5BT); S.gB = (size_t)1152 * 1024 * 2; S.tB = (size_t)256 * 1024 * 2;
              pg8::OpDesc dA; dA.rs = 49152u * 2u; dA.ks = 4u * 768u * 2u; dA.cshift = 4; dA.cstride = 768u * 2u;
              EpiS5A E{(bf16_t*)(ws + WS_YI), (float*)(ws + WS_E)};
              pg8::gemm_phase(F.tid, ring, 1024, dA, pg8::dense_op(1024), S, E); }
            PH_REFRESH();
            REP(41) phase_gmlp(F, kp, l);
            if ((MK_REPEAT) == 42) phase_attention(F, kp, true);
            phase_attention(F, kp, false);
            SEAM(pb + 4);
        }
        if (IN(pb + 5)) { PH_BEGIN(); REP(5) phase_carry_combine(F, kp, l); SEAM(pb + 5); }
        if (IN(pb + 6)) { PH_BEGIN();
            pg8::GroupSched S; S.nM = 2; S.nN = 4; S.nwg = 384; S.G = F.G; S.c = bx;
            S.A = (const char*)(ws + WS_XIN); S.gA = (size_t)512 * 256 * 2; S.tA = (size_t)256 * 256 * 2;
            S.B = (const char*)(ws + WS_S5QM); S.gB = (size_t)1024 * 256 * 2; S.tB = (size_t)256 * 256 * 2;
            EpiS5B E{(const bf16_t*)(ws + WS_YI), (const bf16_t*)(ws + WS_UC), KIN(kp, I_DSK) + l * 768, (bf16_t*)(ws + WS_YC)};
            pg8::gemm_phase(F.tid, ring, 256, pg8::dense_op(256), pg8::dense_op(256), S, E);
            SEAM(pb + 6);
        }
        if (IN(pb + 7)) { PH_BEGIN();
            pg8::DenseSched S; S.init(ws + WS_YC, ws + WS_WGLU, MTOK, 768, 768, F.G, bx);
            EpiGlu E{(const bf16_t*)(ws + WS_YC), KIN(kp, I_BGLU) + l * 768, (bf16_t*)(ws + WS_YC2)};
            pg8::gemm_phase(F.tid, ring, 768, pg8::dense_op(768), pg8::dense_op(768), S, E);
            SEAM(pb + 7);
        }
        if (IN(pb + 8)) { PH_BEGIN();
            { pg8::DenseSched S; S.init(ws + WS_YA, ws + WS_WPA, MTOK, DM, 512, F.G, bx);
              EpiMerge<false> E{(const bf16_t*)(ws + WS_GATES), (bf16_t*)(ws + WS_MERGED)};
              pg8::gemm_phase(F.tid, ring, 512, pg8::dense_op(512), pg8::dense_op(512), S, E); }
            PH_REFRESH();
            { pg8::DenseSched S; S.init(ws + WS_YB, ws + WS_WPB, MTOK, DM, 768, F.G, bx);
              EpiMerge<true> E{(const bf16_t*)(ws + WS_GATES) + 2048, (bf16_t*)(ws + WS_MERGED)};
              pg8::gemm_phase(F.tid, ring, 768, pg8::dense_op(768), pg8::dense_op(768), S, E); }
            PH_REFRESH();
            { pg8::DenseSched S; S.init(ws + WS_YC2, ws + WS_WPC, MTOK, DM, 768, F.G, bx);
              EpiMerge<true> E{(const bf16_t*)(ws + WS_GATES) + 4096, (bf16_t*)(ws + WS_MERGED)};
              pg8::gemm_phase(F.tid, ring, 768, pg8::dense_op(768), pg8::dense_op(768), S, E); }
            SEAM(pb + 8);
        }
        if (IN(pb + 9)) { PH_BEGIN();
            pg8::DenseSched S; S.init(ws + WS_MERGED, ws + WS_WO, MTOK, DM, DM, F.G, bx);
            EpiResid E{(l == 0) ? KIN(kp, I_X) : (const float*)KOUT(kp), KOUT(kp)};
            pg8::gemm_phase(F.tid, ring, DM, pg8::dense_op(DM), pg8::dense_op(DM), S, E);
            SEAM(pb + 9);
        }
        if (IN(pb + 10)) { PH_BEGIN(); phase_ln(F, kp, KIN(kp, I_LN1G) + l * DM, KIN(kp, I_LN1B) + l * DM, true); SEAM(pb + 10); }
        if (IN(pb + 11)) { PH_BEGIN();
            pg8::DenseSched S; S.init(ws + WS_XB, ws + WS_WFF1, MTOK, 2 * DFF, DM, F.G, bx);
            EpiSwiglu E{(bf16_t*)(ws + WS_H)};
            pg8::gemm_phase(F.tid, ring, DM, pg8::dense_op(DM), pg8::dense_op(DM), S, E);
            SEAM(pb + 11);
        }
        if (IN(pb + 12)) { PH_BEGIN();
            pg8::DenseSched S; S.init(ws + WS_H, ws + WS_WFF2, MTOK, DM, DFF, F.G, bx);
            EpiResid E{(const float*)KOUT(kp), KOUT(kp)};
            pg8::gemm_phase(F.tid, ring, DFF, pg8::dense_op(DFF), pg8::dense_op(DFF), S, E);
            SEAM(pb + 12);
        }
        if (IN(pb + 13)) { PH_BEGIN(); phase_ln(F, kp, KIN(kp, I_LN2G) + l * DM, KIN(kp, I_LN2B) + l * DM, l + 1 < DEPTH); SEAM(pb + 13); }
    }
#undef IN
#undef SEAM
}

extern "C" void kernel_launch(void* const* d_in, const int* in_sizes, int n_in, void* d_out, int out_size, void* d_ws, size_t ws_size, hipStream_t stream) {
    static int grid = 0;
    if (grid == 0) {
        if (n_in != 28 || out_size != MTOK * DM || ws_size < WS_END) { fprintf(stderr, "kernel_launch: unexpected problem (n_in %d, out %d, ws %zu, need %zu)\n", n_in, out_size, ws_size, (size_t)WS_END); grid = -1; return; }
        int dev = 0, cus = 0, per_cu = 0;
        if (hipGetDevice(&dev) != hipSuccess || hipDeviceGetAttribute(&cus, hipDeviceAttributeMultiprocessorCount, dev) != hipSuccess) { grid = -1; return; }
        if (hipFuncSetAttribute((const void*)mk_fwd, hipFuncAttributeMaxDynamicSharedMemorySize, LDS_BYTES) != hipSuccess) { fprintf(stderr, "kernel_launch: hipFuncSetAttribute failed\n"); grid = -1; return; }
        if (hipOccupancyMaxActiveBlocksPerMultiprocessor(&per_cu, (const void*)mk_fwd, NWAVES * 64, LDS_BYTES) != hipSuccess || per_cu < 1) { fprintf(stderr, "kernel_launch: occupancy query says %d\n", per_cu); }
        (void)hipGetLastError();
        grid = cus;
    }
    if (grid < 0) return;
    (void)hipMemsetAsync((char*)d_ws + WS_CTL, 0, CTL_ZERO_BYTES, stream);
    Args a{};
    for (int i = 0; i < 28; ++i) a.in[i] = (const float*)d_in[i];
    a.out = (float*)d_out; a.ws = (unsigned char*)d_ws;
#if MK_MULTI
    for (int p = 0; p < 1 + DEPTH * NPH; ++p) { a.ph_lo = p; a.ph_hi = p + 1; hipLaunchKernelGGL(mk_fwd, dim3(grid), dim3(NWAVES * 64), LDS_BYTES, stream, a); }
#else
    a.ph_lo = 0; a.ph_hi = 1 + DEPTH * NPH;
    hipLaunchKernelGGL(mk_fwd, dim3(grid), dim3(NWAVES * 64), LDS_BYTES, stream, a);
#endif
    const hipError_t le = hipPeekAtLastError();
    if (le != hipSuccess) fprintf(stderr, "kernel_launch: launch failed: %s\n", hipGetErrorName(le));
}
```

Before: 19.42 ms.

## Fold LayerNorm into residual epilogues, skip Toeplitz zero tiles, restructure S5 layouts

Several unrelated changes land together. LayerNorm application moves into the next residual GEMM epilogue, which reads per-row stats from a new workspace buffer, and the standalone LN phases now only compute stats. The S5 kernel-weight computation is hoisted into one phase covering all layers, and the Toeplitz S5 GEMM skips K-tiles that are structurally zero. The S5 intermediates get a group-major layout, the attention phase prefetches K/V for its first unit, two phases merge, and the GEMM swizzle group size changes. This removes phases, barriers and wasted MMA work, but adds risk of layout inconsistencies across phases.

```diff
diff --git a/kernel.hip b/kernel.hip
--- a/kernel.hip
+++ b/kernel.hip
@@ -25,7 +25,7 @@
 constexpr float ALPHA = 1.681792830507429f;
 constexpr float LN_EPS = 1e-5f;
 constexpr float LOG2E = 1.4426950408889634f, LN2 = 0.6931471805599453f;
-constexpr int NPH = 14;
+constexpr int NPH = 12;
 
 __device__ const unsigned char T5B[3][129] = {
  {0,1,2,3,4,5,6,7,8,9,10,11,12,13,14,15,16,16,16,16,16,16,17,17,17,17,17,17,17,17,18,18,18,18,18,18,18,18,18,18,19,19,19,19,19,19,19,19,19,19,19,19,19,19,20,20,20,20,20,20,20,20,20,20,20,20,20,20,20,20,20,20,20,21,21,21,21,21,21,21,21,21,21,21,21,21,21,21,21,21,21,21,21,21,21,21,21,21,21,22,22,22,22,22,22,22,22,22,22,22,22,22,22,22,22,22,22,22,22,22,22,22,22,22,22,22,22,22,22},
@@ -56,7 +56,7 @@
 }
 
 namespace pg8 {
-constexpr int BM = 256, BK = 64, HALF = 128, HTB = HALF * BK * 2, STAGE_BYTES = 8 * HTB, NXCD = 8, WGM = 8;
+constexpr int BM = 256, BK = 64, HALF = 128, HTB = HALF * BK * 2, STAGE_BYTES = 8 * HTB, NXCD = 8, WGM = 4;
 __host__ __device__ __forceinline__ int lds_byte(int r, int c) { const int st = (r >> 4) * 2 + (c >> 5), rr = r & 15, cc = c & 31, ob = rr * 64 + cc * 2; return st * 1024 + (ob ^ (((ob >> 9) & 1) << 5)); }
 __host__ __device__ __forceinline__ void stage_rc(int b, int& R, int& C) { const int st = b / 1024, sb = b % 1024, swz = sb ^ (((sb >> 9) & 1) << 5); R = (st >> 1) * 16 + swz / 64; C = (st & 1) * 32 + (swz % 64) / 2; }
 __host__ __device__ __forceinline__ int perm32(int rho) { const int n = rho >> 4, i = rho & 15; return 8 * (i >> 2) + 4 * n + (i & 3); }
@@ -70,7 +70,6 @@
 __device__ __forceinline__ void gemm_phase(const int tid_in, LAS unsigned char* lds, const int K, const OpDesc dA, const OpDesc dB, const Sched& S, const Epi& E) {
     int tid = tid_in; asm volatile("" : "+v"(tid));
     const int wid = __builtin_amdgcn_readfirstlane(tid >> 6), lane = tid & 63, wr = wid >> 2, wc = wid & 3, fr = lane & 15, fq = lane >> 4;
-    const int nt = K / BK;
     unsigned voffA[2], voffB[2];
 #pragma unroll
     for (int i = 0; i < 2; ++i) { int R, C; stage_rc(tid * 16 + i * 8192, R, C); const int Rb = Epi::PERM ? ((R & ~31) + perm32(R & 31)) : R;
@@ -110,6 +109,7 @@
     PG8_STAGE(PG8_SB(1, 0), cB + kstepB, voffB); PG8_STAGE(PG8_SA(1, 0), cA + kstepA, voffA); PG8_STAGE(PG8_SB(1, 1), cB + hstepB + kstepB, voffB);
     PG8_WAIT_V(6); PG8_BAR;
     for (;;) {
+        const int nt = S.ntiles(cur, K / BK);
         const bool has_next = S.next(ui + 1, nxt);
         const char* nA = has_next ? S.pA(nxt) : cA; const char* nB = has_next ? S.pB(nxt) : cB;
         for (int t = 0; t < nt; t += 2) {
@@ -165,6 +165,7 @@
     }
     __device__ __forceinline__ const char* pA(const Unit& u) const { return A + (size_t)u.pm * tA; }
     __device__ __forceinline__ const char* pB(const Unit& u) const { return B + (size_t)u.pn * tB; }
+    __device__ __forceinline__ int ntiles(const Unit&, int full) const { return full; }
 };
 struct SwapSched {
     int nM, nwg, G, c, dil; const char* W; const char* X;
@@ -174,12 +175,14 @@
         const int b = u.pn >> 4, o = (u.pn & 15) * 256, Ls = SEQ / dil, cc = o / Ls, m0 = o % Ls;
         return X + (size_t)(b * SEQ + m0 * dil + cc) * (DM * 2);
     }
+    __device__ __forceinline__ int ntiles(const Unit&, int full) const { return full; }
 };
 struct GroupSched {
-    int nM, nN, nwg, G, c; const char* A; const char* B; size_t gA, tA, gB, tB;
+    int nM, nN, nwg, G, c; const char* A; const char* B; size_t gA, tA, gB, tB; int toep;
     __device__ bool next(int i, Unit& u) const { const int L = i * G + c; if (L >= nwg) return false; const int per = nM * nN; u.g = L / per; const int r = L % per; u.pm = r % nM; u.pn = r / nM; return true; }
     __device__ __forceinline__ const char* pA(const Unit& u) const { return A + (size_t)u.g * gA + (size_t)u.pm * tA; }
     __device__ __forceinline__ const char* pB(const Unit& u) const { return B + (size_t)u.g * gB + (size_t)u.pn * tB; }
+    __device__ __forceinline__ int ntiles(const Unit& u, int full) const { return (toep && u.pn < 4) ? 4 * u.pn + 4 : full; }
 };
 }
 using pg8::Unit;
@@ -197,8 +200,7 @@
 constexpr size_t WS_MISC = WS_WFF2 + (size_t)DM * DFF * 2;
 constexpr size_t MS_BIASR = 0;
 constexpr size_t MS_WTRIL = 64 * 1024;
-constexpr size_t MS_KJ    = MS_WTRIL + 6 * 128 * 128 * 2;
-constexpr size_t MS_END   = MS_KJ + 48 * 64 * 256 * 4;
+constexpr size_t MS_END   = MS_WTRIL + 6 * 128 * 128 * 2;
 constexpr size_t WS_S5BT = ((WS_MISC + MS_END + MiB - 1) / MiB) * MiB;
 constexpr size_t WS_S5QM = WS_S5BT + (size_t)(48 * 1152 + 128) * 1024 * 2;
 constexpr size_t WS_XB   = ((WS_S5QM + (size_t)48 * 1024 * 256 * 2 + MiB - 1) / MiB) * MiB;
@@ -220,8 +222,9 @@
 constexpr size_t WS_E    = WS_YI + (size_t)MTOK * 768 * 2;
 constexpr size_t WS_XIN  = WS_E + (size_t)512 * 48 * 128 * 4;
 constexpr size_t WS_TAB  = WS_XIN + (size_t)48 * 512 * 256 * 2;
-constexpr size_t TAB_PW = 0, TAB_BB = 48 * 64 * 65 * 8, TAB_LAYER = TAB_BB + 48 * 64 * 16 * 8;
-constexpr size_t WS_END  = WS_TAB + DEPTH * TAB_LAYER;
+constexpr size_t TAB_PW = 0, TAB_BB = 48 * 64 * 65 * 8, TAB_KJ = TAB_BB + 48 * 64 * 16 * 8, TAB_LAYER = TAB_KJ + 48 * 64 * 256 * 4;
+constexpr size_t WS_STAT = WS_TAB + DEPTH * TAB_LAYER;
+constexpr size_t WS_END  = WS_STAT + (size_t)MTOK * 8;
 static_assert(WS_H + (size_t)MTOK * DFF * 2 <= WS_LSE, "h overlay fits in the gates");
 static_assert(WS_MERGED + (size_t)MTOK * DM * 2 <= WS_VT, "merged overlay fits in q|k");
 
@@ -333,7 +336,21 @@
         if (pn < 6) run<0>(acc, Q, 1536, row0, pn * 256, bcol0, wr, wc, fr, fq);
         else if (pn < 12) run<1>(acc, Kb, 1536, row0, (pn - 6) * 256, bcol0, wr, wc, fr, fq);
         else if (pn < 15) run<2>(acc, U, 768, row0, (pn - 12) * 256, bcol0, wr, wc, fr, fq);
-        else if (pn < 18) run<1>(acc, UC, 768, row0, (pn - 15) * 256, bcol0, wr, wc, fr, fq);
+        else if (pn < 18) {
+            f32x4 bv[2][2];
+#pragma unroll
+            for (int bj = 0; bj < 2; ++bj)
+#pragma unroll
+                for (int n = 0; n < 2; ++n) bv[bj][n] = *(const f32x4*)(bias + bcol0 + bj * 128 + 4 * n);
+            EPI_ROWS_BEGIN
+#pragma unroll
+                for (int bj = 0; bj < 2; ++bj) { EPI_LOADV(v, ai, bj, m)
+#pragma unroll
+                    for (int j = 0; j < 8; ++j) v[j] += bv[bj][j >> 2][j & 3];
+                    const int cc = (pn - 15) * 256 + bj * 128 + wc * 32 + 8 * fq;
+                    *(u32x4*)(UC + ((size_t)(cc >> 4) * MTOK + row0 + rl) * 16 + (cc & 15)) = pack8(v); }
+            EPI_ROWS_END
+        }
         else run<3>(acc, G, 6144, row0, (pn - 18) * 256, bcol0, wr, wc, fr, fq);
     }
 };
@@ -364,8 +381,8 @@
             EPI_ROWS_BEGIN
 #pragma unroll
                 for (int bj = 0; bj < 2; ++bj) { EPI_LOADV(v, ai, bj, m)
-                    const int col = u.pn * 256 + bj * 128 + wc * 32 + 8 * fq, t = col >> 4, h0 = col & 15;
-                    *(u32x4*)(YI + ((size_t)(n0 + rl) * 64 + t) * 768 + g * 16 + h0) = pack8(v); }
+                    const int col = u.pn * 256 + bj * 128 + wc * 32 + 8 * fq;
+                    *(u32x4*)(YI + (size_t)g * MTOK * 16 + (size_t)(n0 + rl) * 1024 + col) = pack8(v); }
             EPI_ROWS_END
         } else {
             EPI_ROWS_BEGIN
@@ -383,8 +400,8 @@
         EPI_ROWS_BEGIN
 #pragma unroll
             for (int bj = 0; bj < 2; ++bj) { EPI_LOADV(v, ai, bj, m)
-                const int col = u.pn * 256 + bj * 128 + wc * 32 + 8 * fq, t = col >> 4, h0 = col & 15;
-                const size_t off = ((size_t)(n0 + rl) * 64 + t) * 768 + g * 16 + h0;
+                const int col = u.pn * 256 + bj * 128 + wc * 32 + 8 * fq, h0 = col & 15;
+                const size_t off = (size_t)g * MTOK * 16 + (size_t)(n0 + rl) * 1024 + col;
                 float yi[8], uu[8]; unpack8(*(const u32x4*)(YI + off), yi); unpack8(*(const u32x4*)(UC + off), uu);
                 const f32x4 d0 = *(const f32x4*)(dsk + g * 16 + h0), d1 = *(const f32x4*)(dsk + g * 16 + h0 + 4);
 #pragma unroll
@@ -402,7 +419,7 @@
 #pragma unroll
             for (int bj = 0; bj < 2; ++bj) { EPI_LOADV(v, ai, bj, m)
                 const int col = col0 + bj * 128; const size_t off = (size_t)(u.pm * 256 + rl) * 768 + col;
-                float y[8]; unpack8(*(const u32x4*)(YC + off), y);
+                float y[8]; unpack8(*(const u32x4*)(YC + ((size_t)(col >> 4) * MTOK + (size_t)(u.pm * 256 + rl)) * 16 + (col & 15)), y);
                 const f32x4 b0 = *(const f32x4*)(bias + col), b1 = *(const f32x4*)(bias + col + 4);
 #pragma unroll
                 for (int j = 0; j < 8; ++j) v[j] = y[j] * fast_sigmoid(v[j] + (j < 4 ? b0[j & 3] : b1[j & 3]));
@@ -431,17 +448,27 @@
         EPI_ROWS_END
     }
 };
-struct EpiResid {
+template <bool LN> struct EpiResid {
     static constexpr bool PERM = false;
-    const float* xres; float* out;
+    const float* xres; float* out; const f32x2* stat; const float* lng; const float* lnb;
     __device__ __forceinline__ void operator()(const f32x4 (&acc)[2][2][4][2], const Unit& u, int wr, int wc, int fr, int fq) const {
         const int col0 = u.pn * 256 + wc * 32 + 4 * fq;
+        f32x4 gv[2][2], bv[2][2];
+        if (LN) {
+#pragma unroll
+            for (int bj = 0; bj < 2; ++bj)
+#pragma unroll
+                for (int n = 0; n < 2; ++n) { gv[bj][n] = *(const f32x4*)(lng + col0 + bj * 128 + n * 16); bv[bj][n] = *(const f32x4*)(lnb + col0 + bj * 128 + n * 16); }
+        }
         EPI_ROWS_BEGIN
-            const size_t off = (size_t)(u.pm * 256 + rl) * DM + col0;
+            const size_t row = (size_t)(u.pm * 256 + rl), off = row * DM + col0;
+            f32x2 st = {0.f, 1.f}; if (LN) st = stat[row];
 #pragma unroll
             for (int bj = 0; bj < 2; ++bj)
 #pragma unroll
-                for (int n = 0; n < 2; ++n) { const f32x4 xr = *(const f32x4*)(xres + off + bj * 128 + n * 16); *(f32x4*)(out + off + bj * 128 + n * 16) = xr * ALPHA + acc[ai][bj][m][n]; }
+                for (int n = 0; n < 2; ++n) { f32x4 xr = *(const f32x4*)(xres + off + bj * 128 + n * 16);
+                    if (LN) xr = (xr - st.x) * st.y * gv[bj][n] + bv[bj][n];
+                    *(f32x4*)(out + off + bj * 128 + n * 16) = xr * ALPHA + acc[ai][bj][m][n]; }
         EPI_ROWS_END
     }
 };
@@ -465,8 +492,11 @@
 };
 
 __device__ __forceinline__ void transpose_item(const float* W, int K, int N, bf16_t* WT, int k0, int n0s, int n0d, LAS float* scr, int lane) {
-#pragma unroll 8
-    for (int i = 0; i < 32; ++i) { const int kk = 2 * i + (lane >> 5); scr[kk * 33 + (lane & 31)] = W[(size_t)(k0 + kk) * N + n0s + (lane & 31)]; }
+    float wv[32];
+#pragma unroll
+    for (int i = 0; i < 32; ++i) wv[i] = W[(size_t)(k0 + 2 * i + (lane >> 5)) * N + n0s + (lane & 31)];
+#pragma unroll
+    for (int i = 0; i < 32; ++i) scr[(2 * i + (lane >> 5)) * 33 + (lane & 31)] = wv[i];
     asm volatile("s_waitcnt lgkmcnt(0)" ::: "memory");
     const int c = lane & 7;
 #pragma unroll
@@ -507,7 +537,12 @@
     const int gt = F.vcu * 512 + F.tid, NGT = F.G * 512;
     if (l == 0) {
         const f32x4* x4 = (const f32x4*)KIN(kp, I_X); u32x2* o = (u32x2*)(ws + WS_XB);
-        for (size_t i = gt; i < (size_t)MTOK * DM / 4; i += NGT) { const f32x4 v = x4[i]; u32x2 w; w.x = cvt_pk_bf16(v[0], v[1]); w.y = cvt_pk_bf16(v[2], v[3]); o[i] = w; }
+        for (size_t i = gt; i < (size_t)MTOK * DM / 4; i += (size_t)NGT * 8) {
+            f32x4 v[8];
+#pragma unroll
+            for (int j = 0; j < 8; ++j) v[j] = x4[i + (size_t)j * NGT];
+#pragma unroll
+            for (int j = 0; j < 8; ++j) { u32x2 w; w.x = cvt_pk_bf16(v[j][0], v[j][1]); w.y = cvt_pk_bf16(v[j][2], v[j][3]); o[i + (size_t)j * NGT] = w; } }
     }
     { float* br = (float*)(ws + WS_MISC + MS_BIASR); const float* b = KIN(kp, I_BIN) + (size_t)l * NCOLS_IN;
       for (int i = gt; i < NCOLS_IN; i += NGT) br[i] = b[inproj_src_col(i)]; }
@@ -534,29 +569,33 @@
         for (int j = 0; j <= 64; ++j) { PW[j] = (f32x2){(float)pr, (float)pi}; const double nr = pr * abr - pi * abi, ni = pr * abi + pi * abr; pr = nr; pi = ni; }
     }
 }
-__device__ __forceinline__ void phase_kj(const Frame& F, kptr_t kp, int l) {
+__device__ __forceinline__ void phase_kj(const Frame& F, kptr_t kp) {
     unsigned char* ws = KWS(kp);
     const int gt = F.vcu * 512 + F.tid, NGT = F.G * 512;
-    const f32x2* PW = (const f32x2*)(ws + WS_TAB + (size_t)l * TAB_LAYER + TAB_PW); const f32x2* BB = (const f32x2*)(ws + WS_TAB + (size_t)l * TAB_LAYER + TAB_BB);
-    const float* cre = KIN(kp, I_CRE) + (size_t)l * 48 * 16 * 64; const float* cim = KIN(kp, I_CIM) + (size_t)l * 48 * 16 * 64;
-    float* KJ = (float*)(ws + WS_MISC + MS_KJ);
-    for (int i = gt; i < 48 * 64 * 256; i += NGT) {
-        const int h = i & 15, hp = (i >> 4) & 15, j = (i >> 8) & 63, g = i >> 14;
-        float s = 0.f;
+    for (int i = gt; i < DEPTH * 48 * 16 * 64; i += NGT) {
+        const int j = i & 63, hp = (i >> 6) & 15, g = (i >> 10) % 48, l = (i >> 10) / 48;
+        const f32x2* PW = (const f32x2*)(ws + WS_TAB + (size_t)l * TAB_LAYER + TAB_PW); const f32x2* BB = (const f32x2*)(ws + WS_TAB + (size_t)l * TAB_LAYER + TAB_BB);
+        const float* cre = KIN(kp, I_CRE) + ((size_t)l * 48 + g) * 16 * 64 + hp * 64; const float* cim = KIN(kp, I_CIM) + ((size_t)l * 48 + g) * 16 * 64 + hp * 64;
+        float acc[16];
+#pragma unroll
+        for (int h = 0; h < 16; ++h) acc[h] = 0.f;
         for (int p = 0; p < 64; ++p) {
-            const float c_r = cre[(g * 16 + hp) * 64 + p], c_i = cim[(g * 16 + hp) * 64 + p];
-            const f32x2 pw = PW[(size_t)(g * 64 + p) * 65 + j], bb = BB[(size_t)(g * 64 + p) * 16 + h];
+            const float c_r = cre[p], c_i = cim[p]; const f32x2 pw = PW[(size_t)(g * 64 + p) * 65 + j];
             const float wr_ = c_r * pw.x - c_i * pw.y, wi_ = c_r * pw.y + c_i * pw.x;
-            s += wr_ * bb.x - wi_ * bb.y;
-        }
-        KJ[i] = s;
+            const f32x4* bb = (const f32x4*)(BB + (size_t)(g * 64 + p) * 16);
+#pragma unroll
+            for (int h2 = 0; h2 < 8; ++h2) { const f32x4 b = bb[h2]; acc[2 * h2] += wr_ * b[0] - wi_ * b[1]; acc[2 * h2 + 1] += wr_ * b[2] - wi_ * b[3]; }
+        }
+        f32x4* o = (f32x4*)((float*)(ws + WS_TAB + (size_t)l * TAB_LAYER + TAB_KJ) + (((size_t)g * 64 + j) * 16 + hp) * 16);
+#pragma unroll
+        for (int h4 = 0; h4 < 4; ++h4) o[h4] = (f32x4){acc[4 * h4], acc[4 * h4 + 1], acc[4 * h4 + 2], acc[4 * h4 + 3]};
     }
 }
 __device__ __forceinline__ void phase_s5mats(const Frame& F, kptr_t kp, int l) {
     unsigned char* ws = KWS(kp);
     const int gt = F.vcu * 512 + F.tid, NGT = F.G * 512;
     const f32x2* PW = (const f32x2*)(ws + WS_TAB + (size_t)l * TAB_LAYER + TAB_PW); const f32x2* BB = (const f32x2*)(ws + WS_TAB + (size_t)l * TAB_LAYER + TAB_BB);
-    const float* KJ = (const float*)(ws + WS_MISC + MS_KJ);
+    const float* KJ = (const float*)(ws + WS_TAB + (size_t)l * TAB_LAYER + TAB_KJ);
     bf16_t* BT = (bf16_t*)(ws + WS_S5BT);
     for (int i = gt; i < 48 * 1152 * 128; i += NGT) {
         const int ch = i & 127, row = (i >> 7) % 1152, g = (i >> 7) / 1152;
@@ -564,6 +603,7 @@
         float v[8];
         if (row < 1024) {
             const int t = row >> 4, hp = row & 15;
+            if (s >= (t & ~15) + 16) continue;
             if (s <= t) { const float* kq = KJ + (((size_t)g * 64 + (t - s)) * 16 + hp) * 16 + h0; const f32x4 k0v = *(const f32x4*)kq, k1v = *(const f32x4*)(kq + 4);
                 v[0] = k0v[0]; v[1] = k0v[1]; v[2] = k0v[2]; v[3] = k0v[3]; v[4] = k1v[0]; v[5] = k1v[1]; v[6] = k1v[2]; v[7] = k1v[3]; }
             else {
@@ -608,27 +648,28 @@
         tab[i] = (steps >= 0 && steps <= 128) ? rel[(int)T5B[g][steps] * 24 + gh] * LOG2E : -1.0e30f; }
     bf16_t* Qb = (bf16_t*)(ws + WS_Q); const bf16_t* Kb = (const bf16_t*)(ws + WS_K); const bf16_t* VT = (const bf16_t*)(ws + WS_VT);
     const int lane = F.lane, q = lane & 31, hh = lane >> 5, w = F.wave;
+    u32x4 kr[6], vr[6];
+#define ATT_DECODE(u_) const int g = (u_) >> 10, r_ = (u_) & 1023, b = r_ >> 7, r2_ = r_ & 127, h = r2_ >> 4, blk8 = r2_ & 15; \
+        const int dil = (g == 0) ? 1 : (g == 1 ? 4 : 16), Ls = SEQ / dil, nb8 = Ls / 256; const int c = blk8 / nb8, M0 = (blk8 % nb8) * 256, gh = g * 8 + h;
+#define ATT_FETCH(u_) do { ATT_DECODE(u_) \
+        _Pragma("unroll") for (int i = 0; i < 6; ++i) { const int idx = F.tid + 512 * i, row = idx >> 3, ch = idx & 7; int pos = M0 - 128 + row; pos = pos < 0 ? 0 : pos; \
+            kr[i] = *(const u32x4*)(Kb + ((size_t)b * SEQ + (size_t)pos * dil + c) * 1536 + gh * 64 + ch * 8); } \
+        _Pragma("unroll") for (int i = 0; i < 6; ++i) { const int idx = F.tid + 512 * i, dim = idx / 48, ch = idx % 48; int pos = M0 - 128 + ch * 8; pos = pos < 0 ? 0 : pos; \
+            vr[i] = *(const u32x4*)(VT + (size_t)(gh * 64 + dim) * MTOK + (size_t)b * SEQ + (size_t)c * Ls + pos); } } while (0)
+    if (F.vcu < 3072) ATT_FETCH(F.vcu);
     for (int u = F.vcu; u < 3072; u += F.G) {
-        const int g = u >> 10, r = u & 1023, b = r >> 7, r2 = r & 127, h = r2 >> 4, blk8 = r2 & 15;
-        const int dil = (g == 0) ? 1 : (g == 1 ? 4 : 16), Ls = SEQ / dil, nb8 = Ls / 256;
-        const int c = blk8 / nb8, M0 = (blk8 % nb8) * 256, gh = g * 8 + h;
+        ATT_DECODE(u)
         const size_t tq = (size_t)b * SEQ + (size_t)(M0 + 32 * w + q) * dil + c;
         bf16_t* qrow = Qb + tq * 1536 + gh * 64;
         bf16x8 qf[4];
 #pragma unroll
         for (int s = 0; s < 4; ++s) qf[s] = *(const bf16x8*)(qrow + s * 16 + hh * 8);
-        { u32x4 kr[6], vr[6];
-#pragma unroll
-          for (int i = 0; i < 6; ++i) { const int idx = F.tid + 512 * i, row = idx >> 3, ch = idx & 7; int pos = M0 - 128 + row; pos = pos < 0 ? 0 : pos;
-              kr[i] = *(const u32x4*)(Kb + ((size_t)b * SEQ + (size_t)pos * dil + c) * 1536 + gh * 64 + ch * 8); }
-#pragma unroll
-          for (int i = 0; i < 6; ++i) { const int idx = F.tid + 512 * i, dim = idx / 48, ch = idx % 48; int pos = M0 - 128 + ch * 8; pos = pos < 0 ? 0 : pos;
-              vr[i] = *(const u32x4*)(VT + (size_t)(gh * 64 + dim) * MTOK + (size_t)b * SEQ + (size_t)c * Ls + pos); }
-#pragma unroll
-          for (int i = 0; i < 6; ++i) { const int idx = F.tid + 512 * i, row = idx >> 3, ch = idx & 7; *(LAS u32x4*)(lk + row * ATT_KROW + ch * 16) = kr[i]; }
-#pragma unroll
-          for (int i = 0; i < 6; ++i) { const int idx = F.tid + 512 * i, dim = idx / 48, ch = idx % 48; LAS unsigned char* d = lv + dim * ATT_VROW + ch * 16;
-              *(LAS u32x2*)d = (u32x2){vr[i].x, vr[i].y}; *(LAS u32x2*)(d + 8) = (u32x2){vr[i].z, vr[i].w}; } }
+#pragma unroll
+        for (int i = 0; i < 6; ++i) { const int idx = F.tid + 512 * i, row = idx >> 3, ch = idx & 7; *(LAS u32x4*)(lk + row * ATT_KROW + ch * 16) = kr[i]; }
+#pragma unroll
+        for (int i = 0; i < 6; ++i) { const int idx = F.tid + 512 * i, dim = idx / 48, ch = idx % 48; LAS unsigned char* d = lv + dim * ATT_VROW + ch * 16;
+            *(LAS u32x2*)d = (u32x2){vr[i].x, vr[i].y}; *(LAS u32x2*)(d + 8) = (u32x2){vr[i].z, vr[i].w}; }
+        if (u + F.G < 3072) ATT_FETCH(u + F.G);
         __syncthreads();
         const int jmin = (M0 == 0 && w < 4) ? 4 - w : 0;
         const LAS float* tb = tab + gh * 192;
@@ -778,9 +819,9 @@
     }
 }
 
-__device__ __forceinline__ void phase_ln(const Frame& F, kptr_t kp, const float* gam, const float* bet, bool write_bf16) {
+__device__ __forceinline__ void phase_ln(const Frame& F, kptr_t kp, const float* gam, const float* bet, bool final_out) {
     const int gw = F.vcu * NWAVES + F.wave, NGW = F.G * NWAVES;
-    bf16_t* XB = (bf16_t*)(KWS(kp) + WS_XB);
+    bf16_t* XB = (bf16_t*)(KWS(kp) + WS_XB); f32x2* STAT = (f32x2*)(KWS(kp) + WS_STAT);
     for (int r = gw; r < MTOK; r += NGW) {
         f32x4* xr = (f32x4*)(KOUT(kp) + (size_t)r * DM) + F.lane;
         f32x4 v[8]; float s = 0.f;
@@ -790,11 +831,13 @@
 #pragma unroll
         for (int j = 0; j < 8; ++j) { v[j] = v[j] - mean; s2 += (v[j][0] * v[j][0] + v[j][1] * v[j][1]) + (v[j][2] * v[j][2] + v[j][3] * v[j][3]); }
         const float rstd = 1.0f / sqrtf(wave_sum(s2, F.lane) * (1.0f / DM) + LN_EPS);
+        if (F.lane == 0) STAT[r] = (f32x2){mean, rstd};
         u32x2* ob = (u32x2*)(XB + (size_t)r * DM) + F.lane;
 #pragma unroll
         for (int j = 0; j < 8; ++j) { const f32x4 gg = *((const f32x4*)gam + F.lane + 64 * j), bb = *((const f32x4*)bet + F.lane + 64 * j);
-            const f32x4 o = v[j] * rstd * gg + bb; xr[64 * j] = o;
-            if (write_bf16) { u32x2 w; w.x = cvt_pk_bf16(o[0], o[1]); w.y = cvt_pk_bf16(o[2], o[3]); ob[64 * j] = w; } }
+            const f32x4 o = v[j] * rstd * gg + bb;
+            if (final_out) xr[64 * j] = o;
+            else { u32x2 w; w.x = cvt_pk_bf16(o[0], o[1]); w.y = cvt_pk_bf16(o[2], o[3]); ob[64 * j] = w; } }
     }
 }
 
@@ -820,12 +863,11 @@
         Frame F; F.lds = lds; F.tid = tid_; F.lane = tid_ & 63; F.wave = wave_s; F.G = G_; F.vcu = (G_ % 8 == 0) ? (bx % 8) * (G_ / 8) + bx / 8 : bx;
 #define PH_REFRESH() do { unsigned wz2_ = (unsigned)wave_s << 6; asm volatile("" : "+s"(wz2_)); F.tid = (int)__builtin_amdgcn_mbcnt_hi(~0u, __builtin_amdgcn_mbcnt_lo(~0u, wz2_)); F.lane = F.tid & 63; } while (0)
     if (IN(0)) { PH_BEGIN(); phase_tables(F, kp); SEAM(0); }
+    if (IN(1)) { PH_BEGIN(); REP(1) phase_kj(F, kp); SEAM(1); }
     for (int l = 0; l < DEPTH; ++l) {
-        const int pb = 1 + l * NPH;
-        if (IN(pb + 0)) { PH_BEGIN(); REP(0) phase_convert(F, kp, l); SEAM(pb + 0); }
-        if (IN(pb + 1)) { PH_BEGIN(); phase_kj(F, kp, l); SEAM(pb + 1); }
-        if (IN(pb + 2)) { PH_BEGIN(); phase_s5mats(F, kp, l); SEAM(pb + 2); }
-        if (IN(pb + 3)) { PH_BEGIN(); REP(3) {
+        const int pb = 2 + l * NPH;
+        if (IN(pb + 0)) { PH_BEGIN(); REP(0) phase_convert(F, kp, l); REP(2) phase_s5mats(F, kp, l); SEAM(pb + 0); }
+        if (IN(pb + 1)) { PH_BEGIN(); REP(3) {
             const float* biasr = (const float*)(ws + WS_MISC + MS_BIASR);
             { pg8::DenseSched S; S.init(ws + WS_XB, ws + WS_WIN, MTOK, 10752, DM, F.G, bx);
               EpiInProj E{(bf16_t*)(ws + WS_Q), (bf16_t*)(ws + WS_K), (bf16_t*)(ws + WS_U), (bf16_t*)(ws + WS_UC), (bf16_t*)(ws + WS_GATES), biasr};
@@ -846,37 +888,37 @@
               pg8::OpDesc dB = pg8::dense_op(DM); dB.rs = 16u * DM * 2u;
               pg8::gemm_phase(F.tid, ring, DM, pg8::dense_op(DM), dB, S, E); }
             PH_REFRESH(); }
-            SEAM(pb + 3);
-        }
-        if (IN(pb + 4)) { PH_BEGIN();
-            { pg8::GroupSched S; S.nM = 2; S.nN = 5; S.nwg = 480; S.G = F.G; S.c = bx;
-              S.A = (const char*)(ws + WS_UC); S.gA = 32; S.tA = (size_t)256 * 49152 * 2;
+            SEAM(pb + 1);
+        }
+        if (IN(pb + 2)) { PH_BEGIN();
+            REP(40) { PH_REFRESH(); pg8::GroupSched S; S.nM = 2; S.nN = 5; S.nwg = 480; S.G = F.G; S.c = bx; S.toep = 1;
+              S.A = (const char*)(ws + WS_UC); S.gA = (size_t)MTOK * 16 * 2; S.tA = (size_t)256 * 1024 * 2;
               S.B = (const char*)(ws + WS_S5BT); S.gB = (size_t)1152 * 1024 * 2; S.tB = (size_t)256 * 1024 * 2;
-              pg8::OpDesc dA; dA.rs = 49152u * 2u; dA.ks = 4u * 768u * 2u; dA.cshift = 4; dA.cstride = 768u * 2u;
               EpiS5A E{(bf16_t*)(ws + WS_YI), (float*)(ws + WS_E)};
-              pg8::gemm_phase(F.tid, ring, 1024, dA, pg8::dense_op(1024), S, E); }
+              pg8::gemm_phase(F.tid, ring, 1024, pg8::dense_op(1024), pg8::dense_op(1024), S, E); }
             PH_REFRESH();
             REP(41) phase_gmlp(F, kp, l);
             if ((MK_REPEAT) == 42) phase_attention(F, kp, true);
             phase_attention(F, kp, false);
-            SEAM(pb + 4);
-        }
-        if (IN(pb + 5)) { PH_BEGIN(); REP(5) phase_carry_combine(F, kp, l); SEAM(pb + 5); }
-        if (IN(pb + 6)) { PH_BEGIN();
-            pg8::GroupSched S; S.nM = 2; S.nN = 4; S.nwg = 384; S.G = F.G; S.c = bx;
+            SEAM(pb + 2);
+        }
+        if (IN(pb + 3)) { PH_BEGIN(); REP(5) phase_carry_combine(F, kp, l); SEAM(pb + 3); }
+        if (IN(pb + 4)) { PH_BEGIN(); REP(6) { PH_REFRESH();
+            pg8::GroupSched S; S.nM = 2; S.nN = 4; S.nwg = 384; S.G = F.G; S.c = bx; S.toep = 0;
             S.A = (const char*)(ws + WS_XIN); S.gA = (size_t)512 * 256 * 2; S.tA = (size_t)256 * 256 * 2;
             S.B = (const char*)(ws + WS_S5QM); S.gB = (size_t)1024 * 256 * 2; S.tB = (size_t)256 * 256 * 2;
             EpiS5B E{(const bf16_t*)(ws + WS_YI), (const bf16_t*)(ws + WS_UC), KIN(kp, I_DSK) + l * 768, (bf16_t*)(ws + WS_YC)};
-            pg8::gemm_phase(F.tid, ring, 256, pg8::dense_op(256), pg8::dense_op(256), S, E);
-            SEAM(pb + 6);
-        }
-        if (IN(pb + 7)) { PH_BEGIN();
-            pg8::DenseSched S; S.init(ws + WS_YC, ws + WS_WGLU, MTOK, 768, 768, F.G, bx);
+            pg8::gemm_phase(F.tid, ring, 256, pg8::dense_op(256), pg8::dense_op(256), S, E); }
+            SEAM(pb + 4);
+        }
+        if (IN(pb + 5)) { PH_BEGIN(); REP(7) { PH_REFRESH();
+            pg8::DenseSched S; S.init(ws + WS_YC, ws + WS_WGLU, MTOK, 768, 768, F.G, bx); S.tA = (size_t)256 * 32;
+            pg8::OpDesc dA; dA.rs = 32u; dA.ks = 4u * (unsigned)MTOK * 32u; dA.cshift = 4; dA.cstride = (unsigned)MTOK * 32u;
             EpiGlu E{(const bf16_t*)(ws + WS_YC), KIN(kp, I_BGLU) + l * 768, (bf16_t*)(ws + WS_YC2)};
-            pg8::gemm_phase(F.tid, ring, 768, pg8::dense_op(768), pg8::dense_op(768), S, E);
-            SEAM(pb + 7);
-        }
-        if (IN(pb + 8)) { PH_BEGIN();
+            pg8::gemm_phase(F.tid, ring, 768, dA, pg8::dense_op(768), S, E); }
+            SEAM(pb + 5);
+        }
+        if (IN(pb + 6)) { PH_BEGIN();
             { pg8::DenseSched S; S.init(ws + WS_YA, ws + WS_WPA, MTOK, DM, 512, F.G, bx);
               EpiMerge<false> E{(const bf16_t*)(ws + WS_GATES), (bf16_t*)(ws + WS_MERGED)};
               pg8::gemm_phase(F.tid, ring, 512, pg8::dense_op(512), pg8::dense_op(512), S, E); }
@@ -888,28 +930,35 @@
             { pg8::DenseSched S; S.init(ws + WS_YC2, ws + WS_WPC, MTOK, DM, 768, F.G, bx);
               EpiMerge<true> E{(const bf16_t*)(ws + WS_GATES) + 4096, (bf16_t*)(ws + WS_MERGED)};
               pg8::gemm_phase(F.tid, ring, 768, pg8::dense_op(768), pg8::dense_op(768), S, E); }
-            SEAM(pb + 8);
-        }
+            SEAM(pb + 6);
+        }
+        if (IN(pb + 7)) { PH_BEGIN();
+            pg8::DenseSched S; S.init(ws + WS_MERGED, ws + WS_WO, MTOK, DM, DM, F.G, bx);
+            const f32x2* stat = (const f32x2*)(ws + WS_STAT);
+            if (l == 0) { EpiResid<false> E{KIN(kp, I_X), KOUT(kp), stat, nullptr, nullptr};
+                pg8::gemm_phase(F.tid, ring, DM, pg8::dense_op(DM), pg8::dense_op(DM), S, E); }
+            else { EpiResid<true> E{(const float*)KOUT(kp), KOUT(kp), stat, KIN(kp, I_LN2G) + (l - 1) * DM, KIN(kp, I_LN2B) + (l - 1) * DM};
+                pg8::gemm_phase(F.tid, ring, DM, pg8::dense_op(DM), pg8::dense_op(DM), S, E); }
+            SEAM(pb + 7);
+        }
+        if (IN(pb + 8)) { PH_BEGIN(); phase_ln(F, kp, KIN(kp, I_LN1G) + l * DM, KIN(kp, I_LN1B) + l * DM, false); SEAM(pb + 8); }
         if (IN(pb + 9)) { PH_BEGIN();
-            pg8::DenseSched S; S.init(ws + WS_MERGED, ws + WS_WO, MTOK, DM, DM, F.G, bx);
-            EpiResid E{(l == 0) ? KIN(kp, I_X) : (const float*)KOUT(kp), KOUT(kp)};
-            pg8::gemm_phase(F.tid, ring, DM, pg8::dense_op(DM), pg8::dense_op(DM), S, E);
-            SEAM(pb + 9);
-        }
-        if (IN(pb + 10)) { PH_BEGIN(); phase_ln(F, kp, KIN(kp, I_LN1G) + l * DM, KIN(kp, I_LN1B) + l * DM, true); SEAM(pb + 10); }
-        if (IN(pb + 11)) { PH_BEGIN();
             pg8::DenseSched S; S.init(ws + WS_XB, ws + WS_WFF1, MTOK, 2 * DFF, DM, F.G, bx);
             EpiSwiglu E{(bf16_t*)(ws + WS_H)};
             pg8::gemm_phase(F.tid, ring, DM, pg8::dense_op(DM), pg8::dense_op(DM), S, E);
-            SEAM(pb + 11);
-        }
-        if (IN(pb + 12)) { PH_BEGIN();
+#if MK_REPEAT == 11
+            PH_REFRESH(); asm volatile("" : "+s"(bx)); S.init(ws + WS_XB, ws + WS_WFF1, MTOK, 2 * DFF, DM, F.G, bx);
+            pg8::gemm_phase(F.tid, ring, DM, pg8::dense_op(DM), pg8::dense_op(DM), S, E);
+#endif
+            SEAM(pb + 9);
+        }
+        if (IN(pb + 10)) { PH_BEGIN();
             pg8::DenseSched S; S.init(ws + WS_H, ws + WS_WFF2, MTOK, DM, DFF, F.G, bx);
-            EpiResid E{(const float*)KOUT(kp), KOUT(kp)};
+            EpiResid<true> E{(const float*)KOUT(kp), KOUT(kp), (const f32x2*)(ws + WS_STAT), KIN(kp, I_LN1G) + l * DM, KIN(kp, I_LN1B) + l * DM};
             pg8::gemm_phase(F.tid, ring, DFF, pg8::dense_op(DFF), pg8::dense_op(DFF), S, E);
-            SEAM(pb + 12);
-        }
-        if (IN(pb + 13)) { PH_BEGIN(); phase_ln(F, kp, KIN(kp, I_LN2G) + l * DM, KIN(kp, I_LN2B) + l * DM, l + 1 < DEPTH); SEAM(pb + 13); }
+            SEAM(pb + 10);
+        }
+        if (IN(pb + 11)) { PH_BEGIN(); phase_ln(F, kp, KIN(kp, I_LN2G) + l * DM, KIN(kp, I_LN2B) + l * DM, l + 1 == DEPTH); SEAM(pb + 11); }
     }
 #undef IN
 #undef SEAM
@@ -932,9 +981,9 @@
     for (int i = 0; i < 28; ++i) a.in[i] = (const float*)d_in[i];
     a.out = (float*)d_out; a.ws = (unsigned char*)d_ws;
 #if MK_MULTI
-    for (int p = 0; p < 1 + DEPTH * NPH; ++p) { a.ph_lo = p; a.ph_hi = p + 1; hipLaunchKernelGGL(mk_fwd, dim3(grid), dim3(NWAVES * 64), LDS_BYTES, stream, a); }
+    for (int p = 0; p < 2 + DEPTH * NPH; ++p) { a.ph_lo = p; a.ph_hi = p + 1; hipLaunchKernelGGL(mk_fwd, dim3(grid), dim3(NWAVES * 64), LDS_BYTES, stream, a); }
 #else
-    a.ph_lo = 0; a.ph_hi = 1 + DEPTH * NPH;
+    a.ph_lo = 0; a.ph_hi = 2 + DEPTH * NPH;
     hipLaunchKernelGGL(mk_fwd, dim3(grid), dim3(NWAVES * 64), LDS_BYTES, stream, a);
 #endif
     const hipError_t le = hipPeekAtLastError();
```

New measurement: 18.58 ms. -4.3%, faster.
